# Performance work log

Measured on AMD Instinct MI355X. Metric: run time of the kernel, lower is better.

The kernel has to match this reference:

```python
"""Hybrid bidirectional encoder trunk: DEPTH layers, each with two parallel token mixers
(windowed GQA with sink logits, differential attention) merged by per-channel sigmoid
gates, followed by a gated MLP with a centred depthwise convolution.

Inputs:  x (BATCH, SEQ, D_MODEL) float32 plus per-layer parameters stacked on a leading
         DEPTH axis and one T5 relative-position bias table (N_BUCKETS, HA + HB) shared by
         all layers.
Output:  (BATCH, SEQ, D_MODEL)
"""
import math
import jax, jax.numpy as jnp
from jax import lax
import numpy as np

D_MODEL = 1024
BATCH = 8
SEQ = 2048
DEPTH = 4

HEAD_DIM = 64
HA = 8
KV_A = 2
G_A = HA // KV_A
HB = 4
WA = HA * HEAD_DIM
WB = HB * 2 * HEAD_DIM
WINDOW = 128
BLK = 128
QBLK = 128
N_BUCKETS = 32
MAX_DIST = 128
D_FF = 2816
CONV_WIDTH = 3
EPS = 1e-6
QA_W, KA_W, VA_W = WA, KV_A * HEAD_DIM, KV_A * HEAD_DIM
QB_W, KB_W, VB_W = HB * 2 * HEAD_DIM, HB * 2 * HEAD_DIM, HB * 2 * HEAD_DIM
IN_W = QA_W + KA_W + VA_W + QB_W + KB_W + VB_W


def rms_norm(x, g):
    xf = x.astype(jnp.float32)
    y = xf * lax.rsqrt(jnp.mean(xf * xf, axis=-1, keepdims=True) + EPS)
    return (y * g.astype(jnp.float32)).astype(x.dtype)


def t5_bucket(rel):
    """Bidirectional T5 bucket of relative position rel = key_pos - query_pos (int32)."""
    half = N_BUCKETS // 2
    max_exact = half // 2
    ret = jnp.where(rel > 0, half, 0)
    n = jnp.abs(rel)
    nf = jnp.maximum(n, 1).astype(jnp.float32)
    large = max_exact + (jnp.log(nf / max_exact) / math.log(MAX_DIST / max_exact)
                         * (half - max_exact)).astype(jnp.int32)
    large = jnp.minimum(large, half - 1)
    return ret + jnp.where(n < max_exact, n, large)


def windowed_gqa(q, k, v, sink, bias_tab):
    """q (B,S,HA,hd), k/v (B,S,KV_A,hd), sink (HA,), bias_tab (N_BUCKETS,HA) -> (B,S,WA)."""
    B, S = q.shape[0], q.shape[1]
    nb = S // BLK
    qb = q.reshape(B, nb, BLK, KV_A, G_A, HEAD_DIM)

    def band(t):
        tp = jnp.pad(t, ((0, 0), (BLK, BLK), (0, 0), (0, 0))).reshape(B, nb + 2, BLK, KV_A, HEAD_DIM)
        return jnp.concatenate([tp[:, :-2], tp[:, 1:-1], tp[:, 2:]], axis=2)

    kw, vw = band(k), band(v)
    s = jnp.einsum('bnqkgd,bnskd->bnkgqs', qb, kw).astype(jnp.float32) * (HEAD_DIM ** -0.5)
    rel = jnp.arange(3 * BLK)[None, :] - BLK - jnp.arange(BLK)[:, None]
    kpos = (jnp.arange(nb)[:, None] - 1) * BLK + jnp.arange(3 * BLK)[None, :]
    valid = (jnp.abs(rel) <= WINDOW)[None] & ((kpos >= 0) & (kpos < S))[:, None, :]
    bias = bias_tab[t5_bucket(rel)].astype(jnp.float32).transpose(2, 0, 1)
    s = s + bias.reshape(KV_A, G_A, BLK, 3 * BLK)
    s = jnp.where(valid[None, :, None, None], s, -jnp.inf)
    sink_col = jnp.broadcast_to(sink.astype(jnp.float32).reshape(1, 1, KV_A, G_A, 1, 1),
                                s.shape[:-1] + (1,))
    p = jax.nn.softmax(jnp.concatenate([s, sink_col], axis=-1), axis=-1)[..., :-1]
    o = jnp.einsum('bnkgqs,bnskd->bnqkgd', p.astype(v.dtype), vw)
    return o.reshape(B, S, WA)


def diff_attention(q, k, v, lam, lam_init, subln_g, bias_tab):
    """q/k (B,S,HB,2,hd), v (B,S,HB,2hd), lam scalar, bias_tab (N_BUCKETS,HB) -> (B,S,WB)."""
    B, S = q.shape[0], q.shape[1]
    nb = S // QBLK
    qblocks = q.reshape(B, nb, QBLK, HB, 2, HEAD_DIM).transpose(1, 0, 2, 3, 4, 5)
    kpos = jnp.arange(S)

    def one_block(args):
        qb, i = args
        qpos = i * QBLK + jnp.arange(QBLK)
        bias = bias_tab[t5_bucket(kpos[None, :] - qpos[:, None])].astype(jnp.float32)
        bias = bias.transpose(2, 0, 1)
        s = jnp.einsum('bqhcd,bkhcd->bhcqk', qb, k).astype(jnp.float32) * (HEAD_DIM ** -0.5)
        p = jax.nn.softmax(s + bias[None, :, None], axis=-1)
        a = p[:, :, 0] - lam * p[:, :, 1]
        return jnp.einsum('bhqk,bkhe->bqhe', a.astype(v.dtype), v)

    o = lax.map(one_block, (qblocks, jnp.arange(nb)))
    o = o.transpose(1, 0, 2, 3, 4).reshape(B, S, HB, 2 * HEAD_DIM)
    o = rms_norm(o, subln_g) * (1.0 - lam_init)
    return o.reshape(B, S, WB)


def dwconv_centred(u, w, b):
    """u (B,S,C), w (CONV_WIDTH,C), b (C,): centred depthwise conv over positions."""
    S = u.shape[1]
    pad = CONV_WIDTH // 2
    up = jnp.pad(u, ((0, 0), (pad, pad), (0, 0)))
    out = b
    for j in range(CONV_WIDTH):
        out = out + up[:, j:j + S] * w[j]
    return out


def setup_inputs(seed: int = 0) -> dict:
    key = jax.random.key(seed)
    ks = jax.random.split(key, 24)
    f32 = jnp.float32
    nrm = lambda k, shape, s: jax.random.normal(k, shape, f32) * s
    L, D = DEPTH, D_MODEL
    return {
        "x": nrm(ks[0], (BATCH, SEQ, D), 1.0),
        "ln1_g": 1.0 + nrm(ks[1], (L, D), 0.02),
        "w_in": nrm(ks[2], (L, D, IN_W), D ** -0.5),
        "qn_a": 1.0 + nrm(ks[3], (L, HEAD_DIM), 0.02),
        "kn_a": 1.0 + nrm(ks[4], (L, HEAD_DIM), 0.02),
        "sink": nrm(ks[5], (L, HA), 0.5),
        "qn_b": 1.0 + nrm(ks[6], (L, HEAD_DIM), 0.02),
        "kn_b": 1.0 + nrm(ks[7], (L, HEAD_DIM), 0.02),
        "lam_q1": nrm(ks[8], (L, HEAD_DIM), 0.1),
        "lam_k1": nrm(ks[9], (L, HEAD_DIM), 0.1),
        "lam_q2": nrm(ks[10], (L, HEAD_DIM), 0.1),
        "lam_k2": nrm(ks[11], (L, HEAD_DIM), 0.1),
        "subln_g": 1.0 + nrm(ks[12], (L, 2 * HEAD_DIM), 0.02),
        "rel_bias": nrm(ks[13], (N_BUCKETS, HA + HB), 0.5),
        "w_gate": nrm(ks[14], (L, D, 2 * D), D ** -0.5),
        "b_gate": nrm(ks[15], (L, 2 * D), 0.02),
        "w_a_proj": nrm(ks[16], (L, WA, D), WA ** -0.5),
        "w_b_proj": nrm(ks[17], (L, WB, D), WB ** -0.5),
        "w_o": nrm(ks[18], (L, D, D), D ** -0.5),
        "ln2_g": 1.0 + nrm(ks[19], (L, D), 0.02),
        "w_up": nrm(ks[20], (L, D, 2 * D_FF), D ** -0.5),
        "conv_w": nrm(ks[21], (L, CONV_WIDTH, 2 * D_FF), CONV_WIDTH ** -0.5),
        "conv_b": nrm(ks[22], (L, 2 * D_FF), 0.02),
        "w_down": nrm(ks[23], (L, D_FF, D), D_FF ** -0.5),
    }


def reference(x, ln1_g, w_in, qn_a, kn_a, sink, qn_b, kn_b, lam_q1, lam_k1, lam_q2, lam_k2,
              subln_g, rel_bias, w_gate, b_gate, w_a_proj, w_b_proj, w_o, ln2_g, w_up,
              conv_w, conv_b, w_down):
    B, S, D = x.shape
    bias_a, bias_b = rel_bias[:, :HA], rel_bias[:, HA:]
    cuts = np.cumsum([QA_W, KA_W, VA_W, QB_W, KB_W]).tolist()
    for l in range(DEPTH):
        h = rms_norm(x, ln1_g[l])
        z = h @ w_in[l]
        zqa, zka, zva, zqb, zkb, zvb = jnp.split(z, cuts, axis=-1)
        q_a = rms_norm(zqa.reshape(B, S, HA, HEAD_DIM), qn_a[l])
        k_a = rms_norm(zka.reshape(B, S, KV_A, HEAD_DIM), kn_a[l])
        v_a = zva.reshape(B, S, KV_A, HEAD_DIM)
        o_a = windowed_gqa(q_a, k_a, v_a, sink[l], bias_a)
        q_b = rms_norm(zqb.reshape(B, S, HB, 2, HEAD_DIM), qn_b[l])
        k_b = rms_norm(zkb.reshape(B, S, HB, 2, HEAD_DIM), kn_b[l])
        v_b = zvb.reshape(B, S, HB, 2 * HEAD_DIM)
        lam_init = 0.8 - 0.6 * math.exp(-0.3 * l)
        lam = (jnp.exp(jnp.sum(lam_q1[l].astype(jnp.float32) * lam_k1[l].astype(jnp.float32)))
               - jnp.exp(jnp.sum(lam_q2[l].astype(jnp.float32) * lam_k2[l].astype(jnp.float32)))
               + lam_init)
        o_b = diff_attention(q_b, k_b, v_b, lam, lam_init, subln_g[l], bias_b)
        gates = jax.nn.sigmoid(h @ w_gate[l] + b_gate[l])
        g_a, g_b = gates[..., :D], gates[..., D:]
        mix = g_a * (o_a @ w_a_proj[l]) + g_b * (o_b @ w_b_proj[l])
        x = x + mix @ w_o[l]
        h2 = rms_norm(x, ln2_g[l])
        u = dwconv_centred(h2 @ w_up[l], conv_w[l], conv_b[l])
        val, gate = u[..., :D_FF], u[..., D_FF:]
        x = x + (jax.nn.silu(gate) * val) @ w_down[l]
    return x
```

## Files before the change

kernel.hip:

```cpp
#include <hip/hip_runtime.h>
#include <cstdio>
#include <cstdint>
#include <cmath>
#define MK_EDUP 0

namespace nv {
typedef unsigned short bf16;
constexpr int D = 1024, B = 8, S = 2048, T = B * S, L = 4;
constexpr int HA = 8, KVA = 2, HB = 4, HD = 64;
constexpr int INW = 2304, GW = 2048, ZG = INW + GW;
constexpr int FF = 2816, FF2 = 2 * FF;
constexpr int C_QA = 0, C_KA = 512, C_VA = 640, C_QB = 768, C_KB = 1280, C_VB = 1792, C_G = 2304;
constexpr float EPS = 1e-6f;
constexpr float LOG2E = 1.4426950408889634f;
constexpr float C2 = 0.125f * LOG2E;

__device__ __forceinline__ float bf2f(bf16 v) { return __uint_as_float(((unsigned)v) << 16); }
__device__ __forceinline__ bf16 f2bf(float f) { unsigned u = __float_as_uint(f); return (bf16)((u + 0x7fffu + ((u >> 16) & 1u)) >> 16); }
__device__ __forceinline__ float ldf(const float* p) { return *p; }
__device__ __forceinline__ float ldf(const bf16* p) { return bf2f(*p); }

__device__ __forceinline__ int t5_bucket(int rel) {
    const int n = rel < 0 ? -rel : rel; int v;
    if (n < 8) v = n; else if (n < 12) v = 8; else if (n < 16) v = 9; else if (n < 23) v = 10; else if (n < 32) v = 11;
    else if (n < 46) v = 12; else if (n < 64) v = 13; else if (n < 91) v = 14; else v = 15;
    return (rel > 0 ? 16 : 0) + v;
}
__device__ __forceinline__ float ss16(const float* ss, int t) { const float4* p = (const float4*)(ss + (size_t)t * 16); const float4 a = p[0], b = p[1], c = p[2], d = p[3];
    return ((a.x + a.y) + (a.z + a.w)) + ((b.x + b.y) + (b.z + b.w)) + ((c.x + c.y) + (c.z + c.w)) + ((d.x + d.y) + (d.z + d.w)); }
__device__ __forceinline__ float ss16_q(const float* ss, int t, int fq) { const float4 a = *(const float4*)(ss + (size_t)t * 16 + 4 * fq); float s = (a.x + a.y) + (a.z + a.w); s += __shfl_xor(s, 16); s += __shfl_xor(s, 32); return s; }
__device__ __forceinline__ void ss16_store(float* ss, int t, float s, int lane) { if (lane < 16) ss[(size_t)t * 16 + lane] = lane == 0 ? s : 0.f; }
__device__ __forceinline__ float wave_sum(float v) {
#pragma unroll
    for (int o = 1; o < 64; o <<= 1) v += __shfl_xor(v, o);
    return v;
}
__device__ __forceinline__ float wave_max(float v) {
#pragma unroll
    for (int o = 1; o < 64; o <<= 1) v = fmaxf(v, __shfl_xor(v, o));
    return v;
}

template <typename TA>
__global__ void __launch_bounds__(256) n_gemm(const TA* __restrict__ A, int lda, const float* __restrict__ gk, const float* __restrict__ W, int ldw, float* __restrict__ C, int ldc, int K) {
    __shared__ float As[16][68];
    __shared__ float Ws[16][64];
    const int tid = threadIdx.x, tx = tid & 15, ty = tid >> 4;
    const int m0 = blockIdx.y * 64, n0 = blockIdx.x * 64;
    float acc[4][4];
#pragma unroll
    for (int i = 0; i < 4; ++i)
#pragma unroll
        for (int j = 0; j < 4; ++j) acc[i][j] = 0.f;
    for (int k0 = 0; k0 < K; k0 += 16) {
#pragma unroll
        for (int i = 0; i < 4; ++i) { const int e = tid + i * 256, r = e >> 4, c = e & 15; float v = ldf(A + (size_t)(m0 + r) * lda + k0 + c); if (gk) v *= gk[k0 + c]; As[c][r] = v; }
#pragma unroll
        for (int i = 0; i < 4; ++i) { const int e = tid + i * 256, r = e >> 6, c = e & 63; Ws[r][c] = W[(size_t)(k0 + r) * ldw + n0 + c]; }
        __syncthreads();
#pragma unroll
        for (int kk = 0; kk < 16; ++kk) {
            float a[4], b[4];
#pragma unroll
            for (int i = 0; i < 4; ++i) { a[i] = As[kk][ty * 4 + i]; b[i] = Ws[kk][tx * 4 + i]; }
#pragma unroll
            for (int i = 0; i < 4; ++i)
#pragma unroll
                for (int j = 0; j < 4; ++j) acc[i][j] += a[i] * b[j];
        }
        __syncthreads();
    }
#pragma unroll
    for (int i = 0; i < 4; ++i)
#pragma unroll
        for (int j = 0; j < 4; ++j) C[(size_t)(m0 + ty * 4 + i) * ldc + n0 + tx * 4 + j] = acc[i][j];
}

__global__ void __launch_bounds__(256) n_init_x(const float* __restrict__ x, float* __restrict__ xf, bf16* __restrict__ xb, float* __restrict__ ss) {
    const int row = blockIdx.x * 4 + (threadIdx.x >> 6), lane = threadIdx.x & 63;
    float s = 0.f;
    for (int c = lane; c < D; c += 64) { const float v = x[(size_t)row * D + c]; xf[(size_t)row * D + c] = v; xb[(size_t)row * D + c] = f2bf(v); s += v * v; }
    s = wave_sum(s);
    ss16_store(ss, row, s, lane);
}

__global__ void __launch_bounds__(256) n_post_in(const float* __restrict__ Z, const float* __restrict__ ss, const float* __restrict__ qn_a, const float* __restrict__ kn_a,
                                                 const float* __restrict__ qn_b, const float* __restrict__ kn_b, bf16* __restrict__ zg, int row0) {
    const int r = blockIdx.x, t = row0 + r, wave = threadIdx.x >> 6, lane = threadIdx.x & 63;
    const float rs = rsqrtf(ss16(ss, t) * (1.0f / D) + EPS);
    for (int g = wave; g < INW / 64; g += 4) {
        float v = Z[(size_t)r * INW + g * 64 + lane] * rs;
        const float* gain = nullptr; float sc = 1.f;
        if (g < 8) { gain = qn_a; sc = C2; } else if (g < 10) { gain = kn_a; } else if (g < 12) { } else if (g < 20) { gain = qn_b; sc = C2; } else if (g < 28) { gain = kn_b; }
        if (gain) { const float q = wave_sum(v * v); v = v * rsqrtf(q * (1.0f / 64.0f) + EPS) * gain[lane] * sc; }
        zg[(size_t)t * ZG + g * 64 + lane] = f2bf(v);
    }
}
__global__ void __launch_bounds__(256) n_post_gate(const float* __restrict__ G, const float* __restrict__ ss, const float* __restrict__ bg, bf16* __restrict__ zg, int row0) {
    const int r = blockIdx.x, t = row0 + r;
    const float rs = rsqrtf(ss16(ss, t) * (1.0f / D) + EPS);
    for (int c = threadIdx.x; c < GW; c += 256) { const float v = G[(size_t)r * GW + c] * rs + bg[c]; zg[(size_t)t * ZG + C_G + c] = f2bf(1.0f / (1.0f + __expf(-v))); }
}

__global__ void __launch_bounds__(64) n_attn_a(bf16* __restrict__ zg, const float* __restrict__ sink, const float* __restrict__ rel_bias) {
    __shared__ float qs[64]; __shared__ float ps[5 * 64];
    const int t = blockIdx.x, h = blockIdx.y, lane = threadIdx.x, b = t / S, s = t % S, kv = h >> 2;
    qs[lane] = bf2f(zg[(size_t)t * ZG + C_QA + h * 64 + lane]);
    __syncthreads();
    const int j0 = s - 128;
    float sc[5]; float m = sink[h] * LOG2E;
#pragma unroll
    for (int i = 0; i < 5; ++i) {
        const int jj = i * 64 + lane, j = j0 + jj; float v = -1e30f;
        if (jj <= 256 && j >= 0 && j < S) {
            const bf16* kp = zg + (size_t)(b * S + j) * ZG + C_KA + kv * 64; float d = 0.f;
            for (int e = 0; e < 64; ++e) d += qs[e] * bf2f(kp[e]);
            v = d + rel_bias[t5_bucket(j - s) * 12 + h] * LOG2E;
        }
        sc[i] = v; m = fmaxf(m, v);
    }
    m = wave_max(m);
    float l = 0.f;
#pragma unroll
    for (int i = 0; i < 5; ++i) { const float p = (sc[i] > -1e29f) ? exp2f(sc[i] - m) : 0.f; ps[i * 64 + lane] = p; l += p; }
    l = wave_sum(l) + exp2f(sink[h] * LOG2E - m);
    __syncthreads();
    float o = 0.f;
    for (int jj = 0; jj <= 256; ++jj) { const int j = j0 + jj; if (j >= 0 && j < S) o += ps[jj] * bf2f(zg[(size_t)(b * S + j) * ZG + C_VA + kv * 64 + lane]); }
    zg[(size_t)t * ZG + C_QA + h * 64 + lane] = f2bf(o / l);
}

__global__ void __launch_bounds__(256) n_attn_b(bf16* __restrict__ zg, const float* __restrict__ rel_bias, const float* __restrict__ lq1, const float* __restrict__ lk1,
                                               const float* __restrict__ lq2, const float* __restrict__ lk2, const float* __restrict__ subg, float lam_init) {
    __shared__ float qs[128]; __shared__ float av[S]; __shared__ float s1s[S]; __shared__ float red[8]; __shared__ float osum[256];
    const int t = blockIdx.x, h = blockIdx.y, tid = threadIdx.x, lane = tid & 63, wave = tid >> 6, b = t / S, s = t % S;
    if (tid < 128) qs[tid] = bf2f(zg[(size_t)t * ZG + C_QB + h * 128 + tid]);
    float d1 = wave_sum(lq1[lane] * lk1[lane]), d2 = wave_sum(lq2[lane] * lk2[lane]);
    const float lam = __expf(d1) - __expf(d2) + lam_init;
    __syncthreads();
    float m0 = -1e30f, m1 = -1e30f;
#pragma unroll 1
    for (int i = 0; i < 8; ++i) {
        const int j = i * 256 + tid; const bf16* kp = zg + (size_t)(b * S + j) * ZG + C_KB + h * 128; float a0 = 0.f, a1 = 0.f;
#pragma unroll 8
        for (int e = 0; e < 64; ++e) { a0 += qs[e] * bf2f(kp[e]); a1 += qs[64 + e] * bf2f(kp[64 + e]); }
        const float bi = rel_bias[t5_bucket(j - s) * 12 + 8 + h] * LOG2E;
        a0 += bi; a1 += bi; av[j] = a0; s1s[j] = a1; m0 = fmaxf(m0, a0); m1 = fmaxf(m1, a1);
    }
    m0 = wave_max(m0); m1 = wave_max(m1);
    if (lane == 0) { red[wave] = m0; red[4 + wave] = m1; }
    __syncthreads();
    m0 = fmaxf(fmaxf(red[0], red[1]), fmaxf(red[2], red[3])); m1 = fmaxf(fmaxf(red[4], red[5]), fmaxf(red[6], red[7]));
    __syncthreads();
    float l0 = 0.f, l1 = 0.f;
#pragma unroll 1
    for (int i = 0; i < 8; ++i) { const int j = i * 256 + tid; const float p0 = exp2f(av[j] - m0), p1 = exp2f(s1s[j] - m1); av[j] = p0; s1s[j] = p1; l0 += p0; l1 += p1; }
    l0 = wave_sum(l0); l1 = wave_sum(l1);
    if (lane == 0) { red[wave] = l0; red[4 + wave] = l1; }
    __syncthreads();
    l0 = (red[0] + red[1]) + (red[2] + red[3]); l1 = (red[4] + red[5]) + (red[6] + red[7]);
#pragma unroll 1
    for (int i = 0; i < 8; ++i) { const int j = i * 256 + tid; av[j] = av[j] / l0 - lam * (s1s[j] / l1); }
    __syncthreads();
    const int e = tid & 127, half = tid >> 7; float o = 0.f;
    for (int j = half * 1024; j < half * 1024 + 1024; ++j) o += av[j] * bf2f(zg[(size_t)(b * S + j) * ZG + C_VB + h * 128 + e]);
    osum[tid] = o;
    __syncthreads();
    float ov = 0.f, q = 0.f;
    if (tid < 128) { ov = osum[tid] + osum[tid + 128]; q = ov * ov; }
    q = wave_sum(q);
    __syncthreads();
    if (lane == 0) red[wave] = q;
    __syncthreads();
    const float qq = red[0] + red[1];
    if (tid < 128) zg[(size_t)t * ZG + C_QB + h * 128 + tid] = f2bf(ov * rsqrtf(qq * (1.0f / 128.0f) + EPS) * subg[tid] * (1.0f - lam_init));
}

__global__ void __launch_bounds__(256) n_post_mix(const float* __restrict__ PA, const float* __restrict__ PB, const bf16* __restrict__ zg, bf16* __restrict__ mix, int row0) {
    const int r = blockIdx.x, t = row0 + r;
    for (int c = threadIdx.x; c < D; c += 256) {
        const float ga = bf2f(zg[(size_t)t * ZG + C_G + c]), gb = bf2f(zg[(size_t)t * ZG + C_G + D + c]);
        mix[(size_t)t * D + c] = f2bf(ga * PA[(size_t)r * D + c] + gb * PB[(size_t)r * D + c]);
    }
}
__global__ void __launch_bounds__(256) n_post_res(const float* __restrict__ tmp, float* __restrict__ xf, bf16* __restrict__ xb, float* __restrict__ ss_out, int row0) {
    __shared__ float red[4];
    const int r = blockIdx.x, t = row0 + r, lane = threadIdx.x & 63, wave = threadIdx.x >> 6; float s = 0.f;
    for (int c = threadIdx.x; c < D; c += 256) { const float v = xf[(size_t)t * D + c] + tmp[(size_t)r * D + c]; xf[(size_t)t * D + c] = v; xb[(size_t)t * D + c] = f2bf(v); s += v * v; }
    s = wave_sum(s); if (lane == 0) red[wave] = s;
    __syncthreads();
    if (ss_out) ss16_store(ss_out, t, (red[0] + red[1]) + (red[2] + red[3]), threadIdx.x);
}
constexpr int HW = FF / 2;
__global__ void __launch_bounds__(256) n_post_conv(const float* __restrict__ U, const float* __restrict__ ss, const float* __restrict__ cw, const float* __restrict__ cb, bf16* __restrict__ a, int row0, int j0) {
    const int r = blockIdx.x, t = row0 + r;
    const float rs1 = rsqrtf(ss16(ss, t) * (1.0f / D) + EPS);
    const float rs0 = r > 0 ? rsqrtf(ss16(ss, t - 1) * (1.0f / D) + EPS) : 0.f;
    const float rs2 = r < S - 1 ? rsqrtf(ss16(ss, t + 1) * (1.0f / D) + EPS) : 0.f;
    for (int j = threadIdx.x; j < HW; j += 256) {
        float u[2];
#pragma unroll
        for (int gsel = 0; gsel < 2; ++gsel) {
            const int col = gsel * FF + j0 + j, uc = gsel * HW + j;
            const float y1 = U[(size_t)r * (2 * HW) + uc] * rs1;
            const float y0 = r > 0 ? U[(size_t)(r - 1) * (2 * HW) + uc] * rs0 : 0.f;
            const float y2 = r < S - 1 ? U[(size_t)(r + 1) * (2 * HW) + uc] * rs2 : 0.f;
            u[gsel] = cb[col] + cw[col] * y0 + cw[FF2 + col] * y1 + cw[2 * FF2 + col] * y2;
        }
        const float sg = u[1] / (1.0f + __expf(-u[1]));
        a[(size_t)t * FF + j0 + j] = f2bf(sg * u[0]);
    }
}
__global__ void __launch_bounds__(256) n_rowss(const float* __restrict__ xf, float* __restrict__ ss_out) {
    const int row = blockIdx.x * 4 + (threadIdx.x >> 6), lane = threadIdx.x & 63; float s = 0.f;
    for (int c = lane; c < D; c += 64) { const float v = xf[(size_t)row * D + c]; s += v * v; }
    s = wave_sum(s); ss16_store(ss_out, row, s, lane);
}
}


namespace pg8 {
using namespace nv;
#define PG8_LAS __attribute__((address_space(3)))
typedef unsigned short bf16_t;
typedef short bf16x8 __attribute__((ext_vector_type(8)));
typedef float f32x4 __attribute__((ext_vector_type(4)));
typedef unsigned u32x4 __attribute__((ext_vector_type(4)));
typedef unsigned u32x2 __attribute__((ext_vector_type(2)));
constexpr int BM = 256, BK = 64, HALF = 128, HTB = HALF * BK * 2  , STAGE_BYTES = 8 * HTB, NXCD = 8, WGM = 8;
constexpr int XOFF = 131072 + 1024;

__host__ __device__ __forceinline__ int lds_byte(int r, int c) { const int st = (r >> 4) * 2 + (c >> 5), rr = r & 15, cc = c & 31, ob = rr * 64 + cc * 2; return st * 1024 + (ob ^ (((ob >> 9) & 1) << 5)); }
__host__ __device__ __forceinline__ void stage_rc(int b, int& R, int& C) { const int st = b / 1024, sb = b % 1024, swz = sb ^ (((sb >> 9) & 1) << 5); R = (st >> 1) * 16 + swz / 64; C = (st & 1) * 32 + (swz % 64) / 2; }
__host__ __device__ __forceinline__ int perm32(int rho) { const int n = rho >> 4, i = rho & 15; return 8 * (i >> 2) + 4 * n + (i & 3); }

struct Unit { int pm, pn, z; };
typedef float f32x2 __attribute__((ext_vector_type(2))); typedef __bf16 bf16x2_t __attribute__((ext_vector_type(2)));
__device__ __forceinline__ unsigned cvt_pk_bf16(float lo, float hi) { f32x2 v = {lo, hi}; bf16x2_t b = __builtin_convertvector(v, bf16x2_t); return __builtin_bit_cast(unsigned, b); }
__device__ __forceinline__ float bflo(unsigned w) { return __uint_as_float(w << 16); }
__device__ __forceinline__ float bfhi(unsigned w) { return __uint_as_float(w & 0xffff0000u); }

struct SchedStd {
    int nM, nN, nwg, G, c, fix, one, opm, opn; const char* A; const char* Bt; size_t at, bt;
    __device__ void init(const void* A_, int lda, const void* Bt_, int K, int M, int N, int G_, int c_) { fix = 0; one = 0; opm = 0; opn = 0; nM = M / BM; nN = N / BM; nwg = nM * nN; G = G_; c = c_; A = (const char*)A_; Bt = (const char*)Bt_; at = (size_t)BM * lda * 2; bt = (size_t)BM * K * 2; }
    __device__ bool next(int i, Unit& u) const {
        if (one) { if (i > 0) return false; u.pm = opm; u.pn = opn; u.z = 0; return true; }
        const long L = (long)i * G + c; if (L >= nwg) return false;
        int wgid = (int)L; { const int q = nwg / NXCD, r = nwg % NXCD, xcd = wgid % NXCD, off = wgid / NXCD; wgid = (xcd < r ? xcd * (q + 1) : r * (q + 1) + (xcd - r) * q) + off; }
        const int nig = WGM * nN, gid = wgid / nig, fm = gid * WGM, gsz = (nM - fm) < WGM ? (nM - fm) : WGM;
        u.pm = fm + ((wgid % nig) % gsz); u.pn = (wgid % nig) / gsz; u.z = 0; if (fix) { u.pm = 0; u.pn = 0; } return true;
    }
    __device__ __forceinline__ const char* aptr(const Unit& u) const { return A + (size_t)u.pm * at; }
    __device__ __forceinline__ const char* bptr(const Unit& u) const { return Bt + (size_t)u.pn * bt; }
    __device__ __forceinline__ void a_ready(const Unit&) const {}
    __device__ __forceinline__ void done(const Unit&) const {}
};
struct SchedMix {
    SchedStd b; const char* A1; const char* Bt1;
    __device__ bool next(int i, Unit& u) const { if (!b.next(i >> 1, u)) return false; u.z = i & 1; return true; }
    __device__ __forceinline__ const char* aptr(const Unit& u) const { return (u.z ? A1 : b.A) + (size_t)u.pm * b.at; }
    __device__ __forceinline__ const char* bptr(const Unit& u) const { return (u.z ? Bt1 : b.Bt) + (size_t)u.pn * b.bt; }
    __device__ __forceinline__ void a_ready(const Unit&) const {}
    __device__ __forceinline__ void done(const Unit&) const {}
};
struct SchedDown {
    SchedStd b; const float* yb; const float* cw; const float* cb; bf16_t* a;
    __device__ bool next(int i, Unit& u) const { return b.next(i, u); }
    __device__ __forceinline__ const char* aptr(const Unit& u) const { return b.aptr(u); }
    __device__ __forceinline__ const char* bptr(const Unit& u) const { return b.bptr(u); }
    __device__ __forceinline__ void a_ready(const Unit& u) const {
        const int pm = u.pm;
        if (yb)
        for (int idx = threadIdx.x; idx < 2 * FF; idx += 512) {
            const int which = idx >= FF ? 1 : 0, j = idx - which * FF;
            float uv[2];
#pragma unroll
            for (int gs = 0; gs < 2; ++gs) {
                const int col = gs * FF + j; float y0, y1, y2;
                if (which == 0) { y0 = (pm & 7) ? yb[((size_t)(pm - 1) * 4 + 3) * FF2 + col] : 0.f; y1 = yb[((size_t)pm * 4 + 0) * FF2 + col]; y2 = yb[((size_t)pm * 4 + 1) * FF2 + col]; }
                else { y0 = yb[((size_t)pm * 4 + 2) * FF2 + col]; y1 = yb[((size_t)pm * 4 + 3) * FF2 + col]; y2 = ((pm & 7) != 7) ? yb[((size_t)(pm + 1) * 4 + 0) * FF2 + col] : 0.f; }
                uv[gs] = cb[col] + cw[col] * y0 + cw[FF2 + col] * y1 + cw[2 * FF2 + col] * y2;
            }
            const float sg = uv[1] * __builtin_amdgcn_rcpf(1.0f + __builtin_amdgcn_exp2f(-uv[1] * LOG2E));
            a[(size_t)(pm * BM + which * 255) * FF + j] = f2bf(sg * uv[0]);
        }
        asm volatile("s_waitcnt vmcnt(0)" ::: "memory");
        __builtin_amdgcn_s_barrier();
        asm volatile("" ::: "memory");
    }
    __device__ __forceinline__ void done(const Unit&) const {}
};

struct EpiIn {
    static constexpr bool PERM = true, AFTER_DRAIN = false;
    __device__ static constexpr bool zero_after(const Unit&) { return true; }
    bf16_t* zg; const float* ss; const float *qn_a, *kn_a, *qn_b, *kn_b, *bg; int dup;
    __device__ __forceinline__ void operator()(f32x4 (&acc)[2][2][4][2], const Unit& u, int wr, int wc, int fr, int fq, PG8_LAS unsigned char*) const {
#pragma unroll
        for (int rep_ = 0; rep_ <= ((MK_EDUP & 2) ? 1 : 0); ++rep_) {
        if (rep_) {
#pragma unroll
            for (int ai = 0; ai < 2; ++ai)
#pragma unroll
                for (int bj = 0; bj < 2; ++bj)
#pragma unroll
                    for (int m = 0; m < 4; ++m)
#pragma unroll
                        for (int n = 0; n < 2; ++n) asm volatile("" : "+v"(acc[ai][bj][m][n]) :: "memory");
        }
        const int g = u.pn * 4 + wc, colb = u.pn * BM + wc * 64 + 8 * fq;
        const float* gain = nullptr; float sc = 1.f; int mode = 0;
        if (g < 8) { gain = qn_a; sc = C2; mode = 1; } else if (g < 10) { gain = kn_a; mode = 1; } else if (g < 12) { mode = 0; } else if (g < 20) { gain = qn_b; sc = C2; mode = 1; }
        else if (g < 28) { gain = kn_b; mode = 1; } else if (g < 36) { mode = 0; } else { mode = 2; }
        float rsv[2][4];
#pragma unroll
        for (int ai = 0; ai < 2; ++ai)
#pragma unroll
            for (int m = 0; m < 4; ++m) rsv[ai][m] = rsqrtf(ss16_q(ss, u.pm * BM + ai * HALF + wr * 64 + m * 16 + fr, fq) * (1.0f / D) + EPS);
        f32x4 gv[2][2];
#pragma unroll
        for (int bj = 0; bj < 2; ++bj)
#pragma unroll
            for (int n = 0; n < 2; ++n) {
                if (mode == 1) gv[bj][n] = *(const f32x4*)(gain + 32 * bj + 8 * fq + 4 * n) * sc;
                else if (mode == 2) gv[bj][n] = *(const f32x4*)(bg + (colb - C_G) + 32 * bj + 4 * n);
                else gv[bj][n] = (f32x4){1.f, 1.f, 1.f, 1.f};
            }
#pragma unroll
        for (int ai = 0; ai < 2; ++ai)
#pragma unroll
            for (int m = 0; m < 4; ++m) {
                const int row = u.pm * BM + ai * HALF + wr * 64 + m * 16 + fr;
                const float rs = rsv[ai][m];
                f32x4 v[2][2];
#pragma unroll
                for (int bj = 0; bj < 2; ++bj)
#pragma unroll
                    for (int n = 0; n < 2; ++n) v[bj][n] = acc[ai][bj][m][n] * rs;
                if (mode == 1) {
                    float q = 0.f;
#pragma unroll
                    for (int bj = 0; bj < 2; ++bj)
#pragma unroll
                        for (int n = 0; n < 2; ++n) { const f32x4 x = v[bj][n]; q += (x[0] * x[0] + x[1] * x[1]) + (x[2] * x[2] + x[3] * x[3]); }
                    q += __shfl_xor(q, 16); q += __shfl_xor(q, 32);
                    const float r2 = rsqrtf(q * (1.0f / 64.0f) + EPS);
#pragma unroll
                    for (int bj = 0; bj < 2; ++bj)
#pragma unroll
                        for (int n = 0; n < 2; ++n) v[bj][n] = v[bj][n] * r2 * gv[bj][n];
                } else if (mode == 2) {
#pragma unroll
                    for (int bj = 0; bj < 2; ++bj)
#pragma unroll
                        for (int n = 0; n < 2; ++n) { f32x4 x = v[bj][n] + gv[bj][n];
#pragma unroll
                            for (int e = 0; e < 4; ++e) x[e] = __builtin_fmaxf(__builtin_amdgcn_rcpf(1.0f + __builtin_amdgcn_exp2f(-x[e] * LOG2E)), 9.5367431640625e-07f);
                            v[bj][n] = x; }
                }
                bf16_t* rowp = zg + (size_t)row * ZG + colb;
#pragma unroll
                for (int bj = 0; bj < 2; ++bj) { u32x4 w; w.x = cvt_pk_bf16(v[bj][0][0], v[bj][0][1]); w.y = cvt_pk_bf16(v[bj][0][2], v[bj][0][3]); w.z = cvt_pk_bf16(v[bj][1][0], v[bj][1][1]); w.w = cvt_pk_bf16(v[bj][1][2], v[bj][1][3]);
                    *(u32x4*)(rowp + 32 * bj) = w; }
            }
        }
    }
};
struct EpiMix {
    static constexpr bool PERM = true, AFTER_DRAIN = false;
    __device__ static bool zero_after(const Unit& u) { return u.z != 0; }
    const bf16_t* zg; bf16_t* mix;
    __device__ __forceinline__ void operator()(f32x4 (&acc)[2][2][4][2], const Unit& u, int wr, int wc, int fr, int fq, PG8_LAS unsigned char*) const {
        const int col0 = u.pn * BM + wc * 32 + 8 * fq;
#pragma unroll
        for (int ai = 0; ai < 2; ++ai) {
            u32x4 gbv[4][2], gav[4][2];
#pragma unroll
            for (int m = 0; m < 4; ++m)
#pragma unroll
                for (int bj = 0; bj < 2; ++bj) { const size_t go = (size_t)(u.pm * BM + ai * HALF + wr * 64 + m * 16 + fr) * ZG + C_G + col0 + bj * HALF;
                    gbv[m][bj] = *(const u32x4*)(zg + go + D); if (u.z == 0) gav[m][bj] = *(const u32x4*)(zg + go); else gav[m][bj] = (u32x4){0u, 0u, 0u, 0u}; }
#pragma unroll
            for (int m = 0; m < 4; ++m) {
                const int row = u.pm * BM + ai * HALF + wr * 64 + m * 16 + fr;
#pragma unroll
                for (int bj = 0; bj < 2; ++bj) {
                    const int col = col0 + bj * HALF;
                    const u32x4 gb = gbv[m][bj];
                    if (u.z == 0) {
                        const u32x4 ga = gav[m][bj];
                        f32x4 r0, r1;
                        r0[0] = bflo(ga.x) * __builtin_amdgcn_rcpf(bflo(gb.x)); r0[1] = bfhi(ga.x) * __builtin_amdgcn_rcpf(bfhi(gb.x)); r0[2] = bflo(ga.y) * __builtin_amdgcn_rcpf(bflo(gb.y)); r0[3] = bfhi(ga.y) * __builtin_amdgcn_rcpf(bfhi(gb.y));
                        r1[0] = bflo(ga.z) * __builtin_amdgcn_rcpf(bflo(gb.z)); r1[1] = bfhi(ga.z) * __builtin_amdgcn_rcpf(bfhi(gb.z)); r1[2] = bflo(ga.w) * __builtin_amdgcn_rcpf(bflo(gb.w)); r1[3] = bfhi(ga.w) * __builtin_amdgcn_rcpf(bfhi(gb.w));
                        acc[ai][bj][m][0] *= r0; acc[ai][bj][m][1] *= r1;
                    } else {
                        const f32x4 v0 = acc[ai][bj][m][0] * (f32x4){bflo(gb.x), bfhi(gb.x), bflo(gb.y), bfhi(gb.y)}, v1 = acc[ai][bj][m][1] * (f32x4){bflo(gb.z), bfhi(gb.z), bflo(gb.w), bfhi(gb.w)};
                        u32x4 w; w.x = cvt_pk_bf16(v0[0], v0[1]); w.y = cvt_pk_bf16(v0[2], v0[3]); w.z = cvt_pk_bf16(v1[0], v1[1]); w.w = cvt_pk_bf16(v1[2], v1[3]);
                        *(u32x4*)(mix + (size_t)row * D + col) = w;
                    }
                }
            }
            asm volatile("" ::: "memory");
        }
    }
};
struct EpiRes {
    static constexpr bool PERM = false, AFTER_DRAIN = false;
    __device__ static constexpr bool zero_after(const Unit&) { return true; }
    const float* base; float* xf; bf16_t* xb; float* ssn;
    __device__ __forceinline__ void operator()(f32x4 (&acc)[2][2][4][2], const Unit& u, int wr, int wc, int fr, int fq, PG8_LAS unsigned char*) const {
        const int col0 = u.pn * BM + wc * 32 + 4 * fq;
#pragma unroll
        for (int ai = 0; ai < 2; ++ai)
#pragma unroll
            for (int m = 0; m < 4; ++m) {
                const int row = u.pm * BM + ai * HALF + wr * 64 + m * 16 + fr; const size_t off = (size_t)row * D + col0; float q = 0.f;
#pragma unroll
                for (int bj = 0; bj < 2; ++bj)
#pragma unroll
                    for (int n = 0; n < 2; ++n) { const f32x4 bs = *(const f32x4*)(base + off + bj * HALF + n * 16); const f32x4 o = bs + acc[ai][bj][m][n];
                        *(f32x4*)(xf + off + bj * HALF + n * 16) = o; q += (o[0] * o[0] + o[1] * o[1]) + (o[2] * o[2] + o[3] * o[3]);
                        if (xb) { u32x2 w; w.x = cvt_pk_bf16(o[0], o[1]); w.y = cvt_pk_bf16(o[2], o[3]); *(u32x2*)(xb + off + bj * HALF + n * 16) = w; } }
                if (ssn) { q += __shfl_xor(q, 16); q += __shfl_xor(q, 32); if (fq == 0) ssn[(size_t)row * 16 + u.pn * 4 + wc] = q; }
                if (m == 3) asm volatile("" ::: "memory");
            }
    }
};
#define DPPF(oldv, src, ctrl, bc) __int_as_float(__builtin_amdgcn_update_dpp(__float_as_int(oldv), __float_as_int(src), (ctrl), 0xF, 0xF, (bc)))
struct EpiUp {
    static constexpr bool PERM = true, AFTER_DRAIN = false;
    __device__ static constexpr bool zero_after(const Unit&) { return true; }
    bf16_t* a; const float* ss; const float* cw; const float* cb; float* yb; int dup;
    __device__ __forceinline__ void operator()(f32x4 (&acc)[2][2][4][2], const Unit& u, int wr, int wc, int fr, int fq, PG8_LAS unsigned char* lds) const {
        const int wid = wr * 4 + wc;
        PG8_LAS float* X = (PG8_LAS float*)(lds + XOFF);
        float rsv[2][4];
#pragma unroll
        for (int ai = 0; ai < 2; ++ai)
#pragma unroll
            for (int m = 0; m < 4; ++m) rsv[ai][m] = rsqrtf(ss16_q(ss, u.pm * BM + ai * HALF + wr * 64 + m * 16 + fr, fq) * (1.0f / D) + EPS);
#pragma unroll
        for (int ai = 0; ai < 2; ++ai)
#pragma unroll
            for (int m = 0; m < 4; ++m) {
#pragma unroll
                for (int bj = 0; bj < 2; ++bj)
#pragma unroll
                    for (int n = 0; n < 2; ++n) acc[ai][bj][m][n] *= rsv[ai][m];
            }
#pragma unroll
        for (int ai = 0; ai < 2; ++ai) {
            if (fr == 0) {
#pragma unroll
                for (int bj = 0; bj < 2; ++bj)
#pragma unroll
                    for (int n = 0; n < 2; ++n) *(PG8_LAS f32x4*)(X + ((wid * 2 + ai) * 2 + 0) * 64 + 32 * bj + 8 * fq + 4 * n) = acc[ai][bj][0][n];
            }
            if (fr == 15) {
#pragma unroll
                for (int bj = 0; bj < 2; ++bj)
#pragma unroll
                    for (int n = 0; n < 2; ++n) *(PG8_LAS f32x4*)(X + ((wid * 2 + ai) * 2 + 1) * 64 + 32 * bj + 8 * fq + 4 * n) = acc[ai][bj][3][n];
            }
        }
        {
            const int ccol = u.pn * 128 + wc * 32 + 8 * fq;
            if (wr == 0 && fr < 2) {
#pragma unroll
                for (int bj = 0; bj < 2; ++bj)
#pragma unroll
                    for (int n = 0; n < 2; ++n) *(f32x4*)(yb + ((size_t)u.pm * 4 + fr) * FF2 + bj * FF + ccol + 4 * n) = acc[0][bj][0][n];
            }
            if (wr == 1 && fr >= 14) {
#pragma unroll
                for (int bj = 0; bj < 2; ++bj)
#pragma unroll
                    for (int n = 0; n < 2; ++n) *(f32x4*)(yb + ((size_t)u.pm * 4 + 2 + (fr - 14)) * FF2 + bj * FF + ccol + 4 * n) = acc[1][bj][3][n];
            }
        }
        asm volatile("s_waitcnt lgkmcnt(0)" ::: "memory"); __builtin_amdgcn_s_barrier(); asm volatile("" ::: "memory");
#pragma unroll
        for (int rep_ = 0; rep_ <= ((MK_EDUP & 1) ? 1 : 0); ++rep_) {
        if (rep_) {
#pragma unroll
            for (int ai = 0; ai < 2; ++ai)
#pragma unroll
                for (int bj = 0; bj < 2; ++bj)
#pragma unroll
                    for (int m = 0; m < 4; ++m)
#pragma unroll
                        for (int n = 0; n < 2; ++n) asm volatile("" : "+v"(acc[ai][bj][m][n]) :: "memory");
        }
#pragma unroll
        for (int n = 0; n < 2; ++n) {
            const int ccol = u.pn * 128 + wc * 32 + 8 * fq + 4 * n;
            f32x4 w0[2], w1[2], w2[2], bb[2];
#pragma unroll
            for (int bj = 0; bj < 2; ++bj) { w0[bj] = *(const f32x4*)(cw + bj * FF + ccol); w1[bj] = *(const f32x4*)(cw + FF2 + bj * FF + ccol); w2[bj] = *(const f32x4*)(cw + 2 * FF2 + bj * FF + ccol); bb[bj] = *(const f32x4*)(cb + bj * FF + ccol); }
#pragma unroll
            for (int ai = 0; ai < 2; ++ai) {
                const int pw = wr ? wid - 4 : wid + 4, pai = wr ? ai : 0;
                const int nw = wr ? wid - 4 : wid + 4, nai = wr ? 1 : ai;
                f32x4 xp[2], xn[2];
#pragma unroll
                for (int bj = 0; bj < 2; ++bj) { xp[bj] = *(PG8_LAS f32x4*)(X + ((pw * 2 + pai) * 2 + 1) * 64 + 32 * bj + 8 * fq + 4 * n); xn[bj] = *(PG8_LAS f32x4*)(X + ((nw * 2 + nai) * 2 + 0) * 64 + 32 * bj + 8 * fq + 4 * n); }
#pragma unroll
                for (int m = 0; m < 4; ++m) {
                    const int trow = ai * HALF + wr * 64 + m * 16 + fr;
                    float uv[2][4];
#pragma unroll
                    for (int bj = 0; bj < 2; ++bj)
#pragma unroll
                        for (int e = 0; e < 4; ++e) {
                            const float cur = acc[ai][bj][m][n][e];
                            float rp, rn;
                            if (m > 0) rp = DPPF(0.f, acc[ai][bj][m > 0 ? m - 1 : 0][n][e], 0x121, true); else rp = xp[bj][e];
                            if (m < 3) rn = DPPF(0.f, acc[ai][bj][m < 3 ? m + 1 : 3][n][e], 0x12F, true); else rn = xn[bj][e];
                            const float prev = DPPF(rp, cur, 0x111, false), next = DPPF(rn, cur, 0x101, false);
                            uv[bj][e] = bb[bj][e] + w0[bj][e] * prev + w1[bj][e] * cur + w2[bj][e] * next;
                        }
                    f32x4 o;
#pragma unroll
                    for (int e = 0; e < 4; ++e) o[e] = uv[0][e] * uv[1][e] * __builtin_amdgcn_rcpf(1.0f + __builtin_amdgcn_exp2f(-uv[1][e] * LOG2E));
                    u32x2 w; w.x = cvt_pk_bf16(o[0], o[1]); w.y = cvt_pk_bf16(o[2], o[3]);
                    if (trow != 0 && trow != 255) *(u32x2*)(a + (size_t)(u.pm * BM + trow) * FF + ccol) = w;
                    asm volatile("" ::: "memory");
                }
            }
        }
        }
    }
};

template <class Epi, class Sched, bool ALIGN_EPI = false, bool SP2 = false>
__device__ __forceinline__ void gemm_phase(PG8_LAS unsigned char* lds, const int K, const int lda, const Sched& S, const Epi& E) {
    int tid_ = threadIdx.x; asm volatile("" : "+v"(tid_));
    const int tid = tid_, wid = __builtin_amdgcn_readfirstlane(tid >> 6), lane = tid & 63, wr = wid >> 2, wc = wid & 3, fr = lane & 15, fq = lane >> 4;
    const int nt = K / BK;
    unsigned voffA[2], voffB[2];
#pragma unroll
    for (int i = 0; i < 2; ++i) { int R, C; stage_rc(tid * 16 + i * 8192, R, C); const int Rb = Epi::PERM ? ((R & ~31) + perm32(R & 31)) : R;
        voffA[i] = (unsigned)(R * lda + C) * 2u; voffB[i] = (unsigned)(Rb * K + C) * 2u; }
    const size_t kstep = (size_t)(BK * 2);
    const size_t hstepB = (size_t)HALF * K * 2;
    const size_t hstepA = (size_t)HALF * lda * 2;
    const unsigned ldsw = (unsigned)wid * 1024u;
    const int aoff = lds_byte(wr * 64 + fr, fq * 8), boff = lds_byte(wc * 32 + fr, fq * 8);
#define PG8_SA(b, h) (((b) * 2 + (h)) * HTB)
#define PG8_SB(b, h) ((4 + (b) * 2 + (h)) * HTB)
#define PG8_STAGE(bufoff, gbase, voff) do { _Pragma("unroll") for (int _i = 0; _i < 2; ++_i) \
        __builtin_amdgcn_global_load_lds((const unsigned*)((const char*)(gbase) + (voff)[_i]), (PG8_LAS unsigned*)(lds + (bufoff) + ldsw + _i * 8192), 16, 0, 0); } while (0)
#define PG8_LDA(dst, b, h) do { _Pragma("unroll") for (int m = 0; m < 4; ++m) _Pragma("unroll") for (int k = 0; k < 2; ++k) dst[m][k] = *(const PG8_LAS bf16x8*)(lds + PG8_SA(b, h) + aoff + m * 2048 + k * 1024); } while (0)
#define PG8_LDB(dst, b, h) do { _Pragma("unroll") for (int n = 0; n < 2; ++n) _Pragma("unroll") for (int k = 0; k < 2; ++k) dst[n][k] = *(const PG8_LAS bf16x8*)(lds + PG8_SB(b, h) + boff + n * 2048 + k * 1024); } while (0)
#define PG8_MMA(ai, bj, At, Bt) do { __builtin_amdgcn_s_setprio(1); _Pragma("unroll") for (int m = 0; m < 4; ++m) _Pragma("unroll") for (int n = 0; n < 2; ++n) _Pragma("unroll") for (int k = 0; k < 2; ++k) \
        acc[ai][bj][m][n] = __builtin_amdgcn_mfma_f32_16x16x32_bf16(Bt[n][k], At[m][k], acc[ai][bj][m][n], 0, 0, 0); __builtin_amdgcn_s_setprio(0); } while (0)
#define PG8_WAIT_V(n) asm volatile("s_waitcnt vmcnt(" #n ")" ::: "memory")
#define PG8_WAIT_L(n) asm volatile("s_waitcnt lgkmcnt(" #n ")" ::: "memory")
#define PG8_BAR __builtin_amdgcn_s_barrier()
#define PG8_SCHED __builtin_amdgcn_sched_barrier(0)
    Unit cur, nxt; int ui = 0;
    if (!S.next(0, cur)) return;
    f32x4 acc[2][2][4][2];
#pragma unroll
    for (int a = 0; a < 2; ++a)
#pragma unroll
        for (int b = 0; b < 2; ++b)
#pragma unroll
            for (int m = 0; m < 4; ++m)
#pragma unroll
                for (int n = 0; n < 2; ++n) acc[a][b][m][n] = (f32x4){0.f, 0.f, 0.f, 0.f};
    bf16x8 At[4][2], B0[2][2], B1[2][2];
    const char* cA = S.aptr(cur); const char* cB = S.bptr(cur);
    S.a_ready(cur);
    if constexpr (SP2) {
        PG8_STAGE(PG8_SB(0, 0), cB, voffB); PG8_STAGE(PG8_SB(0, 1), cB + hstepB, voffB); PG8_STAGE(PG8_SA(0, 0), cA, voffA); PG8_STAGE(PG8_SA(0, 1), cA + hstepA, voffA);
        if (wr == 1) PG8_BAR;
        PG8_WAIT_V(2); PG8_BAR;
        PG8_STAGE(PG8_SB(1, 0), cB + kstep, voffB); PG8_STAGE(PG8_SA(1, 0), cA + kstep, voffA); PG8_STAGE(PG8_SB(1, 1), cB + hstepB + kstep, voffB);
        PG8_WAIT_V(6); PG8_BAR;
    } else {
        PG8_STAGE(PG8_SB(0, 0), cB, voffB); PG8_STAGE(PG8_SA(0, 0), cA, voffA); PG8_STAGE(PG8_SB(0, 1), cB + hstepB, voffB); PG8_STAGE(PG8_SA(0, 1), cA + hstepA, voffA);
        if (wr == 1) PG8_BAR;
        PG8_WAIT_V(4); PG8_BAR;
        PG8_STAGE(PG8_SB(1, 0), cB + kstep, voffB); PG8_STAGE(PG8_SA(1, 0), cA + kstep, voffA); PG8_STAGE(PG8_SB(1, 1), cB + hstepB + kstep, voffB);
        PG8_WAIT_V(6); PG8_BAR;
    }
    for (;;) {
        const bool has_next = S.next(ui + 1, nxt);
        const char* nA = has_next ? S.aptr(nxt) : cA; const char* nB = has_next ? S.bptr(nxt) : cB;
        for (int t = 0; t < nt; t += 2) {
            const bool last = (t == nt - 2);
            const char* a1 = cA + (size_t)(t + 1) * kstep;
            const char* a2 = last ? nA : cA + (size_t)(t + 2) * kstep; const char* b2 = last ? nB : cB + (size_t)(t + 2) * kstep;
            const char* a3 = a2 + kstep; const char* b3 = b2 + kstep;
            if (last && has_next) S.a_ready(nxt);
            if constexpr (SP2) {
            PG8_LDB(B0, 0, 0); PG8_LDB(B1, 0, 1); PG8_SCHED; PG8_LDA(At, 0, 0); PG8_STAGE(PG8_SA(1, 1), a1 + hstepA, voffA);
            PG8_WAIT_V(8); PG8_WAIT_L(0); PG8_BAR; PG8_MMA(0, 0, At, B0); PG8_MMA(0, 1, At, B1); PG8_BAR; PG8_SCHED;
            PG8_LDA(At, 0, 1); PG8_STAGE(PG8_SB(0, 0), b2, voffB); PG8_STAGE(PG8_SB(0, 1), b2 + hstepB, voffB); PG8_STAGE(PG8_SA(0, 0), a2, voffA);
            PG8_WAIT_V(8); PG8_WAIT_L(0); PG8_BAR; PG8_MMA(1, 0, At, B0); PG8_MMA(1, 1, At, B1); PG8_BAR; PG8_SCHED;
            PG8_LDB(B0, 1, 0); PG8_LDB(B1, 1, 1); PG8_SCHED; PG8_LDA(At, 1, 0); PG8_STAGE(PG8_SA(0, 1), a2 + hstepA, voffA);
            PG8_WAIT_V(8); PG8_WAIT_L(0); PG8_BAR; PG8_MMA(0, 0, At, B0); PG8_MMA(0, 1, At, B1); PG8_BAR; PG8_SCHED;
            PG8_LDA(At, 1, 1); PG8_STAGE(PG8_SB(1, 0), b3, voffB); PG8_STAGE(PG8_SB(1, 1), b3 + hstepB, voffB); PG8_STAGE(PG8_SA(1, 0), a3, voffA);
            PG8_WAIT_V(8); PG8_WAIT_L(0); PG8_BAR; PG8_MMA(1, 0, At, B0); PG8_MMA(1, 1, At, B1); PG8_BAR; PG8_SCHED;
            } else {
            PG8_LDB(B0, 0, 0); PG8_SCHED; PG8_LDA(At, 0, 0); PG8_STAGE(PG8_SA(1, 1), a1 + hstepA, voffA);
            PG8_WAIT_L(8); PG8_BAR; PG8_WAIT_L(0); PG8_MMA(0, 0, At, B0); PG8_BAR; PG8_SCHED;
            PG8_LDB(B1, 0, 1); PG8_STAGE(PG8_SB(0, 0), b2, voffB);
            PG8_BAR; PG8_WAIT_L(0); PG8_MMA(0, 1, At, B1); PG8_BAR;
            PG8_LDA(At, 0, 1); PG8_STAGE(PG8_SA(0, 0), a2, voffA);
            PG8_BAR; PG8_WAIT_L(0); PG8_MMA(1, 0, At, B0); PG8_BAR; PG8_SCHED;
            PG8_STAGE(PG8_SB(0, 1), b2 + hstepB, voffB);
            PG8_WAIT_V(6); PG8_BAR; PG8_MMA(1, 1, At, B1); PG8_BAR;
            PG8_LDB(B0, 1, 0); PG8_SCHED; PG8_LDA(At, 1, 0); PG8_STAGE(PG8_SA(0, 1), a2 + hstepA, voffA);
            PG8_WAIT_L(8); PG8_BAR; PG8_WAIT_L(0); PG8_MMA(0, 0, At, B0); PG8_BAR; PG8_SCHED;
            PG8_LDB(B1, 1, 1); PG8_STAGE(PG8_SB(1, 0), b3, voffB);
            PG8_BAR; PG8_WAIT_L(0); PG8_MMA(0, 1, At, B1); PG8_BAR;
            PG8_LDA(At, 1, 1); PG8_STAGE(PG8_SA(1, 0), a3, voffA);
            PG8_BAR; PG8_WAIT_L(0); PG8_MMA(1, 0, At, B0); PG8_BAR; PG8_SCHED;
            PG8_STAGE(PG8_SB(1, 1), b3 + hstepB, voffB);
            PG8_WAIT_V(6); PG8_BAR; PG8_MMA(1, 1, At, B1); PG8_BAR;
            }
        }
        if constexpr (ALIGN_EPI) { if (wr == 0) PG8_BAR; }
        if constexpr (!Epi::AFTER_DRAIN) { E(acc, cur, wr, wc, fr, fq, lds); S.done(cur); }
        if (!has_next) break;
        if (Epi::zero_after(cur)) {
#pragma unroll
        for (int a = 0; a < 2; ++a)
#pragma unroll
            for (int b = 0; b < 2; ++b)
#pragma unroll
                for (int m = 0; m < 4; ++m)
#pragma unroll
                    for (int n = 0; n < 2; ++n) acc[a][b][m][n] = (f32x4){0.f, 0.f, 0.f, 0.f};
        }
        cur = nxt; cA = nA; cB = nB; ++ui;
        if constexpr (ALIGN_EPI) { if (wr == 1) PG8_BAR; }
    }
    PG8_WAIT_V(0);
    if constexpr (!ALIGN_EPI) { if (wr == 0) PG8_BAR; }
    PG8_BAR;
    if constexpr (Epi::AFTER_DRAIN) { E.fused(acc, cur, wr, wc, fr, fq, lds, wid, lane); S.done(cur); }
#undef PG8_SA
#undef PG8_SB
#undef PG8_STAGE
#undef PG8_LDA
#undef PG8_LDB
#undef PG8_MMA
#undef PG8_WAIT_V
#undef PG8_WAIT_L
#undef PG8_BAR
#undef PG8_SCHED
}
}

namespace att {
using namespace nv;
#define ALAS __attribute__((address_space(3)))
typedef short bf16x8 __attribute__((ext_vector_type(8)));
typedef short s16x4 __attribute__((ext_vector_type(4)));
typedef float f32x16 __attribute__((ext_vector_type(16)));
typedef float f32x4 __attribute__((ext_vector_type(4)));
typedef unsigned u32x4 __attribute__((ext_vector_type(4)));
typedef unsigned u32x2 __attribute__((ext_vector_type(2)));
typedef short v4i16_t __attribute__((ext_vector_type(4)));
typedef float f32x2_t __attribute__((ext_vector_type(2))); typedef __bf16 bf16x2_t __attribute__((ext_vector_type(2)));
constexpr int LUT_OFF = 98304, LUT_STRIDE = 520, GT_OFF = LUT_OFF + 12 * LUT_STRIDE * 4;
static_assert(GT_OFF + 512 <= 131072, "attention tables inside the ring region");
constexpr float NEG = -30000.f, THR = 6.f;
__device__ __forceinline__ unsigned cvtpk(float lo, float hi) { f32x2_t v = {lo, hi}; bf16x2_t b = __builtin_convertvector(v, bf16x2_t); return __builtin_bit_cast(unsigned, b); }
__device__ __forceinline__ s16x4 vtr(ALAS const unsigned char* p) { return __builtin_bit_cast(s16x4, __builtin_amdgcn_ds_read_tr16_b64_v4i16((ALAS v4i16_t*)p)); }
__device__ __forceinline__ void glds16(const void* gsrc, unsigned lds_dst) { unsigned keep;
    asm volatile("s_mov_b32 %0, m0\n\ts_mov_b32 m0, %2\n\ts_nop 0\n\tglobal_load_lds_dwordx4 %1, off\n\ts_mov_b32 m0, %0" : "=&s"(keep) : "v"(gsrc), "s"(lds_dst) : "memory"); }
__device__ __forceinline__ float swap_add(float v) { auto rr = __builtin_amdgcn_permlane32_swap(__float_as_uint(v), __float_as_uint(v), false, false); return __uint_as_float(rr[0]) + __uint_as_float(rr[1]); }
__device__ __forceinline__ float swap_max(float v) { auto rr = __builtin_amdgcn_permlane32_swap(__float_as_uint(v), __float_as_uint(v), false, false); return fmaxf(__uint_as_float(rr[0]), __uint_as_float(rr[1])); }
#define MX3(a, b, c) __builtin_fmaxf(__builtin_fmaxf((a), (b)), (c))

__device__ __forceinline__ void attn_tables(ALAS unsigned char* lds, const float* __restrict__ lutg, const float* __restrict__ subg, float osc) {
    int tid = threadIdx.x; asm volatile("" : "+v"(tid));
    ALAS float* lut = (ALAS float*)(lds + LUT_OFF); ALAS float* gt = (ALAS float*)(lds + GT_OFF);
    for (int i = tid; i < 12 * LUT_STRIDE; i += 512) lut[i] = lutg[i];
    if (tid < 128) gt[tid] = subg[tid] * osc;
    __syncthreads();
}
template <bool ISB, int VAR = 0>
__device__ __forceinline__ void attn_unit(ALAS unsigned char* lds, bf16* zg, const float* __restrict__ lutg, int b, int hsel, int q0, const float* __restrict__ sinkp, float lam, float osc, const float* __restrict__ subg, bf16* odry) {
    int tid_ = threadIdx.x; asm volatile("" : "+v"(tid_));
    const int tid = tid_, lane = tid & 63, r32 = lane & 31, hi = lane >> 5; const int wid = __builtin_amdgcn_readfirstlane(tid >> 6);
    constexpr int NDV = ISB ? 4 : 2, BUF = ISB ? 32768 : 16384, VOFF = ISB ? 16384 : 8192;
    const int map = ISB ? (wid >> 2) : 0, qsub = ISB ? (wid & 3) : (wid & 1), gsel = ISB ? 0 : (wid >> 1);
    const int head = ISB ? hsel : hsel * 4 + gsel;
    const int qrow0 = q0 + 32 * qsub;
    const int qcol = ISB ? (C_QB + head * 128 + map * 64) : (C_QA + head * 64);
    const int kcol = ISB ? (C_KB + head * 128) : (C_KA + hsel * 64);
    const int vcol = ISB ? (C_VB + head * 128) : (C_VA + hsel * 64);
    const size_t rowbase = (size_t)b * S;
    int kt0 = 0, kt1 = S / 64;
    if (!ISB) { kt0 = q0 / 64 - 2; if (kt0 < 0) kt0 = 0; kt1 = q0 / 64 + 3; if (kt1 > S / 64) kt1 = S / 64; }
    const int nt = kt1 - kt0;
    ALAS float* lut = (ALAS float*)(lds + LUT_OFF) + (ISB ? 8 + head : hsel * 4 + gsel) * LUT_STRIDE;
    ALAS float* gt = (ALAS float*)(lds + GT_OFF);
    const float sink2 = ISB ? 0.f : sinkp[head] * LOG2E;
    bf16x8 qr[4];
    { const bf16* qp = zg + (rowbase + qrow0 + r32) * ZG + qcol + hi * 8;
#pragma unroll
      for (int d0 = 0; d0 < 4; ++d0) qr[d0] = *(const bf16x8*)(qp + d0 * 16); }
    const unsigned lds0 = (unsigned)(size_t)lds;
    const bf16* kp_[2]; const bf16* vp_[2];
#pragma unroll
    for (int i_ = 0; i_ < 2; ++i_) { const int p_ = ISB ? wid * 2 + i_ : wid;
        kp_[i_] = zg + (rowbase + (size_t)kt0 * 64 + lane) * ZG + kcol + (ISB ? (p_ >> 3) * 64 + (p_ & 7) * 8 : wid * 8);
        vp_[i_] = zg + (rowbase + (size_t)kt0 * 64 + 16 * (p_ & 3) + (lane >> 2)) * ZG + vcol + 32 * (p_ >> 2) + 8 * (lane & 3); }
#define ATT_ISSUE(bo) do { \
        _Pragma("unroll") for (int i_ = 0; i_ < (ISB ? 2 : 1); ++i_) { const int p_ = ISB ? wid * 2 + i_ : wid; \
            glds16(kp_[i_], (unsigned)__builtin_amdgcn_readfirstlane((int)(lds0 + (bo) + p_ * 1024))); \
            glds16(vp_[i_], (unsigned)__builtin_amdgcn_readfirstlane((int)(lds0 + (bo) + VOFF + p_ * 1024))); \
            kp_[i_] += 64 * ZG; vp_[i_] += 64 * ZG; } } while (0)
#define ATT_SB() __builtin_amdgcn_sched_barrier(0)
    float mhat = 0.f, l = 0.f;
    f32x16 o[NDV];
#pragma unroll
    for (int d = 0; d < NDV; ++d)
#pragma unroll
        for (int r = 0; r < 16; ++r) o[d][r] = 0.f;
    const int kfo = (ISB ? map * 8192 : 0) + hi * 1024 + r32 * 16;
    const int vfo = VOFF + ((lane >> 4) & 1) * 32 + (lane & 3) * 8 + (4 * hi + ((lane & 15) >> 2)) * 64;
    u32x4 pw[4];
#define ATT_QK(P0, P1, t, so) do { const int kb_ = (t) * 64; float cf_ = 0.f; \
        if (ISB) { if (kb_ - qrow0 - 31 >= 91) cf_ = lut[256 + 128]; else if (kb_ + 63 - qrow0 <= -91) cf_ = lut[256 - 128]; } \
        const float c0_ = cf_ - mhat; f32x16 ci_; _Pragma("unroll") for (int r = 0; r < 16; ++r) ci_[r] = c0_; \
        ALAS const unsigned char* kp = lds + (so) + kfo; \
        P0 = __builtin_amdgcn_mfma_f32_32x32x16_bf16(*(ALAS const bf16x8*)(kp), qr[0], ci_, 0, 0, 0); \
        P1 = __builtin_amdgcn_mfma_f32_32x32x16_bf16(*(ALAS const bf16x8*)(kp + 512), qr[0], ci_, 0, 0, 0); \
        _Pragma("unroll") for (int d0 = 1; d0 < 4; ++d0) { \
            P0 = __builtin_amdgcn_mfma_f32_32x32x16_bf16(*(ALAS const bf16x8*)(kp + d0 * 2048), qr[d0], P0, 0, 0, 0); \
            P1 = __builtin_amdgcn_mfma_f32_32x32x16_bf16(*(ALAS const bf16x8*)(kp + d0 * 2048 + 512), qr[d0], P1, 0, 0, 0); } } while (0)
#define ATT_DECIDE(P0, P1, t, first) do { const int kb_ = (t) * 64; \
        if (!ISB || !((kb_ - qrow0 - 31 >= 91) || (kb_ + 63 - qrow0 <= -91))) { \
            ALAS const float* lp = lut + (kb_ - (qrow0 + r32) + 256 + 4 * hi); \
            _Pragma("unroll") for (int r = 0; r < 16; ++r) { P0[r] += lp[(r & 3) + 8 * (r >> 2)]; P1[r] += lp[32 + (r & 3) + 8 * (r >> 2)]; } } \
        float rm_; { float a = MX3(P0[0], P0[1], P1[0]), c = MX3(P0[2], P0[3], P1[1]); a = MX3(a, P1[2], P1[3]); \
            _Pragma("unroll") for (int r = 4; r < 16; r += 4) { a = MX3(a, P0[r], P0[r + 1]); c = MX3(c, P0[r + 2], P0[r + 3]); a = MX3(a, P1[r], P1[r + 1]); c = MX3(c, P1[r + 2], P1[r + 3]); } \
            rm_ = swap_max(__builtin_fmaxf(a, c)); } \
        if ((first) || __any(rm_ > THR)) { const float dl = (first) ? rm_ : __builtin_fmaxf(rm_, 0.f); mhat += dl; \
            _Pragma("unroll") for (int r = 0; r < 16; ++r) { P0[r] -= dl; P1[r] -= dl; } \
            if (!(first)) { const float f = __builtin_amdgcn_exp2f(-dl); l *= f; \
                _Pragma("unroll") for (int d = 0; d < NDV; ++d) _Pragma("unroll") for (int r = 0; r < 16; ++r) o[d][r] *= f; } } } while (0)
#define ATT_FINISH(P0, P1) do { float sacc = 0.f; \
        _Pragma("unroll") for (int r = 0; r < 16; ++r) { P0[r] = __builtin_amdgcn_exp2f(P0[r]); P1[r] = __builtin_amdgcn_exp2f(P1[r]); sacc += P0[r] + P1[r]; } \
        l += sacc; \
        pw[0] = (u32x4){cvtpk(P0[0], P0[1]), cvtpk(P0[2], P0[3]), cvtpk(P0[4], P0[5]), cvtpk(P0[6], P0[7])}; \
        pw[1] = (u32x4){cvtpk(P0[8], P0[9]), cvtpk(P0[10], P0[11]), cvtpk(P0[12], P0[13]), cvtpk(P0[14], P0[15])}; \
        pw[2] = (u32x4){cvtpk(P1[0], P1[1]), cvtpk(P1[2], P1[3]), cvtpk(P1[4], P1[5]), cvtpk(P1[6], P1[7])}; \
        pw[3] = (u32x4){cvtpk(P1[8], P1[9]), cvtpk(P1[10], P1[11]), cvtpk(P1[12], P1[13]), cvtpk(P1[14], P1[15])}; } while (0)
#define ATT_LDV(dst, d) do { _Pragma("unroll") for (int ks = 0; ks < 4; ++ks) { dst[2 * ks] = vtr(vp + (d) * 4096 + ks * 1024); dst[2 * ks + 1] = vtr(vp + (d) * 4096 + ks * 1024 + 512); } } while (0)
#define ATT_VF(src, ks) (bf16x8){src[2 * (ks)][0], src[2 * (ks)][1], src[2 * (ks)][2], src[2 * (ks)][3], src[2 * (ks) + 1][0], src[2 * (ks) + 1][1], src[2 * (ks) + 1][2], src[2 * (ks) + 1][3]}
#define ATT_PVD(src, d) do { __builtin_amdgcn_s_setprio(1); _Pragma("unroll") for (int ks = 0; ks < 4; ++ks) o[d] = __builtin_amdgcn_mfma_f32_32x32x16_bf16(ATT_VF(src, ks), __builtin_bit_cast(bf16x8, pw[ks]), o[d], 0, 0, 0); __builtin_amdgcn_s_setprio(0); } while (0)
#define ATT_PV(so) do { ALAS const unsigned char* vp = lds + (so) + vfo; s16x4 va[8], vb[8]; \
        ATT_LDV(va, 0); ATT_LDV(vb, 1); ATT_SB(); ATT_PVD(va, 0); ATT_SB(); \
        if (NDV == 4) { ATT_LDV(va, 2); ATT_SB(); ATT_PVD(vb, 1); ATT_SB(); ATT_LDV(vb, 3); ATT_SB(); ATT_PVD(va, 2); ATT_SB(); ATT_PVD(vb, 3); } \
        else { ATT_PVD(vb, 1); } } while (0)
#define ATT_SLOT(i) (ISB ? (((i) % 3) * BUF) : ((i) * BUF))
#define ATT_STEP(i, PC0, PC1, PP0, PP1) do { \
        if (ISB) { asm volatile("s_waitcnt vmcnt(0)" ::: "memory"); __syncthreads(); if ((i) + 1 < nt) ATT_ISSUE(ATT_SLOT((i) + 1)); } \
        ATT_QK(PC0, PC1, kt0 + (i), ATT_SLOT(i)); ATT_SB(); \
        ATT_FINISH(PP0, PP1); ATT_SB(); \
        ATT_PV(ATT_SLOT((i) - 1)); ATT_SB(); \
        ATT_DECIDE(PC0, PC1, kt0 + (i), false); ATT_SB(); } while (0)
    f32x16 pA0, pA1, pB0, pB1;
    if (ISB) { ATT_ISSUE(0); asm volatile("s_waitcnt vmcnt(0)" ::: "memory"); __syncthreads(); if (nt > 1) ATT_ISSUE(BUF); }
    else {
#pragma unroll 1
        for (int i = 0; i < nt; ++i) ATT_ISSUE(i * BUF);
        asm volatile("s_waitcnt vmcnt(0)" ::: "memory"); __syncthreads();
    }
    ATT_QK(pA0, pA1, kt0, 0); ATT_SB();
    ATT_DECIDE(pA0, pA1, kt0, true); ATT_SB();
    int i = 1;
#pragma unroll 1
    for (; i + 1 < nt; i += 2) {
        ATT_STEP(i, pB0, pB1, pA0, pA1);
        ATT_STEP(i + 1, pA0, pA1, pB0, pB1);
    }
    if (i < nt) {
        ATT_STEP(i, pB0, pB1, pA0, pA1);
        ATT_FINISH(pB0, pB1); ATT_SB(); ATT_PV(ATT_SLOT(nt - 1));
    } else {
        ATT_FINISH(pA0, pA1); ATT_SB(); ATT_PV(ATT_SLOT(nt - 1));
    }
#undef ATT_ISSUE
#undef ATT_SB
#undef ATT_QK
#undef ATT_DECIDE
#undef ATT_FINISH
#undef ATT_PV
#undef ATT_LDV
#undef ATT_VF
#undef ATT_PVD
#undef ATT_SLOT
#undef ATT_STEP
    l = swap_add(l);
    if (!ISB) l += __builtin_amdgcn_exp2f(sink2 - mhat);
    const float inv = 1.0f / l;
    constexpr int DVE = ISB ? 128 : 64, SPITCH = DVE * 2 + 8;
    bf16* obase = odry ? odry + (rowbase + qrow0) * D + (ISB ? (512 + head * 128) : (head * 64)) : zg + (rowbase + qrow0) * ZG + (ISB ? (C_QB + head * 128) : (C_QA + head * 64));
    const size_t opitch = odry ? D : ZG;
    ALAS unsigned char* stg = lds + (ISB ? qsub * 16384 : wid * 4608);
#define ATT_OUT() do { asm volatile("s_waitcnt lgkmcnt(0)" ::: "memory"); \
        constexpr int LPR = DVE / 8, RPI = 64 / LPR;   \
        _Pragma("unroll") for (int i_ = 0; i_ < 32 / RPI; ++i_) { const int row_ = i_ * RPI + lane / LPR, ch_ = lane % LPR; \
            const u32x2 a_ = *(ALAS const u32x2*)(stg + row_ * SPITCH + ch_ * 16), b_ = *(ALAS const u32x2*)(stg + row_ * SPITCH + ch_ * 16 + 8); \
            *(u32x4*)(obase + (size_t)row_ * opitch + ch_ * 8) = (u32x4){a_.x, a_.y, b_.x, b_.y}; } } while (0)
    if (ISB) {
        __syncthreads();
        ALAS float* cs = (ALAS float*)lds;
        if (map == 1) { const float sc = -lam * inv;
#pragma unroll
            for (int d = 0; d < NDV; ++d)
#pragma unroll
                for (int r = 0; r < 16; ++r) cs[(qsub * 64 + d * 16 + r) * 64 + lane] = o[d][r] * sc; }
        __syncthreads();
        if (map == 0) {
            float q = 0.f;
#pragma unroll
            for (int d = 0; d < NDV; ++d)
#pragma unroll
                for (int r = 0; r < 16; ++r) { const float v = o[d][r] * inv + cs[(qsub * 64 + d * 16 + r) * 64 + lane]; o[d][r] = v; q += v * v; }
            q = swap_add(q);
            const float rstd = rsqrtf(q * (1.0f / 128.0f) + EPS);
            asm volatile("s_waitcnt lgkmcnt(0)" ::: "memory");
#pragma unroll
            for (int d = 0; d < NDV; ++d)
#pragma unroll
                for (int g4 = 0; g4 < 4; ++g4) { const int dv0 = 32 * d + 8 * g4 + 4 * hi; const f32x4 gv = *(ALAS const f32x4*)(gt + dv0);
                    u32x2 w; w.x = cvtpk(o[d][4 * g4] * rstd * gv[0], o[d][4 * g4 + 1] * rstd * gv[1]); w.y = cvtpk(o[d][4 * g4 + 2] * rstd * gv[2], o[d][4 * g4 + 3] * rstd * gv[3]);
                    *(ALAS u32x2*)(stg + r32 * SPITCH + dv0 * 2) = w; }
            ATT_OUT();
        }
    } else {
        __syncthreads();
#pragma unroll
        for (int d = 0; d < NDV; ++d)
#pragma unroll
            for (int g4 = 0; g4 < 4; ++g4) { const int dv0 = 32 * d + 8 * g4 + 4 * hi;
                u32x2 w; w.x = cvtpk(o[d][4 * g4] * inv, o[d][4 * g4 + 1] * inv); w.y = cvtpk(o[d][4 * g4 + 2] * inv, o[d][4 * g4 + 3] * inv);
                *(ALAS u32x2*)(stg + r32 * SPITCH + dv0 * 2) = w; }
        ATT_OUT();
    }
#undef ATT_OUT
    __syncthreads();
}
#undef MX3
}

#ifndef MK_VAR
#define MK_VAR 0
#endif
namespace mk {
using namespace nv;
constexpr int NWAVES = 8;
constexpr size_t MiB = 1u << 20;
constexpr size_t WS_CTL = 0, CTL_ZERO_BYTES = 1 * MiB;
constexpr size_t WS_LUT = 512 * 1024;
constexpr size_t WS_SS = 1 * MiB;
constexpr size_t WS_XB = 6 * MiB;
constexpr size_t WS_ZG = 38 * MiB;
constexpr size_t WS_A = 38 * MiB;
constexpr size_t WS_YB = 126 * MiB;
constexpr size_t WS_MIX = 174 * MiB;
constexpr size_t WS_W = 206 * MiB;
constexpr size_t WL_IN = 0, WL_A = (size_t)ZG * D, WL_B = WL_A + (size_t)D * 512, WL_O = WL_B + (size_t)D * 512, WL_UP = WL_O + (size_t)D * D, WL_DN = WL_UP + (size_t)FF2 * D, WL_END = WL_DN + (size_t)D * FF;
constexpr size_t WS_TMPA = 322 * MiB, WS_TMPB = 344 * MiB;
constexpr size_t WS_END = 352 * MiB;
static_assert(WS_W + 4 * WL_END * 2 <= WS_TMPA && WS_YB + (size_t)64 * 4 * FF2 * 4 <= WS_MIX && WS_A + (size_t)T * FF * 2 <= WS_YB, "d_ws map");
constexpr int CW_Q = 2048;
constexpr int CW_BAR = 4096;
constexpr int N_PHASES = 1 + 6 * L;
constexpr int RING_OFF = 0, RING_BYTES = 131072, LDSCTL_OFF = RING_BYTES, MISC_OFF = LDSCTL_OFF + 320;
constexpr int LDS_BYTES = 147456;
static_assert(pg8::XOFF + 8192 <= LDS_BYTES && MISC_OFF + 128 <= pg8::XOFF, "LDS map");

#define GAS __attribute__((address_space(1)))
#define LAS __attribute__((address_space(3)))
typedef unsigned v4u __attribute__((ext_vector_type(4)));
typedef float f32x4 __attribute__((ext_vector_type(4)));
typedef GAS unsigned gu32;
#define RLX_AGENT __ATOMIC_RELAXED, __HIP_MEMORY_SCOPE_AGENT
#define LDS_WAIT() asm volatile("s_waitcnt lgkmcnt(0)" ::: "memory")
#define VM_WAIT() asm volatile("s_waitcnt vmcnt(0)" ::: "memory")
__device__ __forceinline__ unsigned f2bfu(float f) { unsigned u = __builtin_bit_cast(unsigned, f); return (u + 0x7fffu + ((u >> 16) & 1u)) >> 16; }
__device__ __forceinline__ unsigned pk2(float lo, float hi) { return f2bfu(lo) | (f2bfu(hi) << 16); }

#define XB_TMO      128
#define XB_XCNT(j)  (256  + 64 * (j))
#define XB_XSUB(j)  (1280 + 64 * (j))
#define XB_XGEN(j)  (2304 + 64 * (j))
#define XB_TOP      3328
#define XB_TOPGEN   3392
#define XCD_BAR_WORDS 3456
#define XB_SPIN_CAP (1u << 18)

__device__ __forceinline__ unsigned xb_ld(unsigned* p)              { return __hip_atomic_load(p, __ATOMIC_RELAXED, __HIP_MEMORY_SCOPE_AGENT); }
__device__ __forceinline__ unsigned xb_add(unsigned* p, unsigned v) { return __hip_atomic_fetch_add(p, v, __ATOMIC_RELAXED, __HIP_MEMORY_SCOPE_AGENT); }
__device__ __forceinline__ unsigned xb_xcc_id() { return (unsigned)__builtin_amdgcn_s_getreg((3 << 11) | 20) & 0xFu; }
#define XB_SPIN(cond, bar) do { unsigned _sp = 0; while (cond) { __builtin_amdgcn_s_sleep(1); \
    if ((++_sp & 255u) == 0u) { if (xb_ld(&(bar)[XB_TMO])) break; if (_sp > XB_SPIN_CAP) { atomicAdd(&(bar)[XB_TMO], 1u); break; } } } } while (0)

struct XcdBarrier {
    unsigned* bar; unsigned x;
    volatile LAS unsigned* st;
};

__device__ __forceinline__ XcdBarrier xcd_barrier_post(unsigned* bar, volatile LAS unsigned* st) {
    XcdBarrier b; b.bar = bar; b.x = xb_xcc_id(); b.st = st;
    if (threadIdx.x == 0) (void)xb_add(&bar[XB_XCNT(b.x)], 1u);
    return b;
}
__device__ __forceinline__ void xcd_barrier_complete(unsigned* bar, unsigned x, unsigned& nloc, unsigned& nx) {
    const unsigned G = gridDim.x * gridDim.y * gridDim.z;
    unsigned sum, cnt, mine, sp = 0u;
    for (;;) {
        sum = 0u; cnt = 0u; mine = 0u;
#pragma unroll
        for (unsigned j = 0; j < 16; ++j) { const unsigned c = xb_ld(&bar[XB_XCNT(j)]); sum += c; cnt += (c > 0u) ? 1u : 0u; mine = (j == x) ? c : mine; }
        if (sum == G) break;
        __builtin_amdgcn_s_sleep(1);
        if ((++sp & 255u) == 0u) { if (xb_ld(&bar[XB_TMO])) break; if (sp > XB_SPIN_CAP) { atomicAdd(&bar[XB_TMO], 1u); break; } }
    }
    nloc = mine > 0u ? mine : 1u; nx = cnt > 0u ? cnt : 1u;
}

__device__ __forceinline__ void xcd_barrier(const XcdBarrier& b) {
    asm volatile("s_waitcnt vmcnt(0)" ::: "memory");
    __syncthreads();
    if (threadIdx.x == 0) {
        unsigned* bar = b.bar;
        __builtin_amdgcn_s_waitcnt(0);
        unsigned nloc = b.st[0], nx = b.st[1];
        if (nloc == 0u) { xcd_barrier_complete(bar, b.x, nloc, nx); b.st[0] = nloc; b.st[1] = nx; }
        const unsigned old = xb_add(&bar[XB_XSUB(b.x)], 1u);
        const unsigned gen = old / nloc;
        if (old + 1u == (gen + 1u) * nloc) {
            __builtin_amdgcn_fence(__ATOMIC_RELEASE, "agent");
            asm volatile("s_waitcnt vmcnt(0)" ::: "memory");
            const unsigned og = xb_add(&bar[XB_TOP], 1u);
            const unsigned tg = og / nx;
            if (og + 1u == (tg + 1u) * nx) xb_add(&bar[XB_TOPGEN], 1u);
            else XB_SPIN(xb_ld(&bar[XB_TOPGEN]) == tg, bar);
            __builtin_amdgcn_fence(__ATOMIC_ACQUIRE, "agent");
            xb_add(&bar[XB_XGEN(b.x)], 1u);
            asm volatile("s_waitcnt vmcnt(0)" ::: "memory");
        } else {
            XB_SPIN(xb_ld(&bar[XB_XGEN(b.x)]) == gen, bar);
            __builtin_amdgcn_fence(__ATOMIC_ACQUIRE, "agent");
            asm volatile("s_waitcnt vmcnt(0)" ::: "memory");
        }
    }
    __syncthreads();
}


struct Args { const float* in[24]; float* out; unsigned char* ws; int ph_lo, ph_hi, li, pad; };

__device__ __forceinline__ void p0_transpose_item(const float* __restrict__ W, int ldw, int K, int k0, int n0, bf16* __restrict__ WT, int vrow0, const float* __restrict__ gain, LAS float* scr, int lane) {
    float v[32];
    const float* wp = W + (size_t)(k0 + (lane >> 5)) * ldw + n0 + (lane & 31);
#pragma unroll
    for (int i = 0; i < 32; ++i) v[i] = __builtin_nontemporal_load(wp + (size_t)(2 * i) * ldw);
    if (gain) {
#pragma unroll
        for (int i = 0; i < 32; ++i) v[i] *= gain[k0 + 2 * i + (lane >> 5)];
    }
#pragma unroll
    for (int i = 0; i < 32; ++i) scr[(2 * i + (lane >> 5)) * 33 + (lane & 31)] = v[i];
    LDS_WAIT(); asm volatile("" ::: "memory");
    const int c = lane & 7;
#pragma unroll
    for (int j = 0; j < 4; ++j) { const int n = (lane >> 3) + 8 * j; const LAS float* s = scr + (8 * c) * 33 + n;
        v4u o; o.x = pk2(s[0 * 33], s[1 * 33]); o.y = pk2(s[2 * 33], s[3 * 33]); o.z = pk2(s[4 * 33], s[5 * 33]); o.w = pk2(s[6 * 33], s[7 * 33]);
        *(GAS v4u*)(WT + (size_t)(vrow0 + n) * K + k0 + 8 * c) = o; }
    LDS_WAIT(); asm volatile("" ::: "memory");
}
__device__ __forceinline__ int vrow_in(int c) { const int pn = c >> 8, cr = c & 255, wc = cr >> 6, bj = (cr >> 5) & 1; return pn * 256 + bj * 128 + wc * 32; }
__device__ __forceinline__ int vrow_up(int c) { const int gs = c >= FF ? 1 : 0, cc = c - gs * FF, pn = cc >> 7, wc = (cc >> 5) & 3; return pn * 256 + gs * 128 + wc * 32; }

__global__ void __launch_bounds__(NWAVES * 64, 2) skel_fwd(Args args) {
    extern __shared__ __attribute__((aligned(16))) unsigned char lds_raw[];
    LAS unsigned char* lds = (LAS unsigned char*)lds_raw;
    volatile LAS unsigned* MISC = (volatile LAS unsigned*)(lds + MISC_OFF);
    const int G = gridDim.x; int vcu; { const int bx = blockIdx.x; vcu = (G % 8 == 0) ? (bx % 8) * (G / 8) + bx / 8 : bx; }
    unsigned char* ws = args.ws;
    gu32* ctl = (gu32*)(ws + WS_CTL);
    float* ss = (float*)(ws + WS_SS); bf16* xb = (bf16*)(ws + WS_XB); bf16* zg = (bf16*)(ws + WS_ZG); bf16* abuf = (bf16*)(ws + WS_A); float* yb = (float*)(ws + WS_YB);
    bf16* mix = (bf16*)(ws + WS_MIX); bf16* wbase = (bf16*)(ws + WS_W); float* xf = args.out;
    float* lutg = (float*)(ws + WS_LUT);
    for (int u = threadIdx.x; u < (LDS_BYTES - LDSCTL_OFF) / 4; u += NWAVES * 64) ((LAS unsigned*)(lds + LDSCTL_OFF))[u] = 0u;
    __syncthreads();
    XcdBarrier bar = xcd_barrier_post((unsigned*)(ctl + CW_BAR) + args.li * XCD_BAR_WORDS, MISC + 8);

#pragma unroll 1
    for (int ph = args.ph_lo; ph < args.ph_hi; ++ph) {
        const int l = ph > 0 ? (ph - 1) / 6 : 0, p = ph > 0 ? (ph - 1) % 6 + 1 : 0;
        bf16* wl = wbase + (size_t)l * WL_END;
        float* ss1 = ss + (size_t)((2 * l) & 3) * T * 16; float* ss2 = ss + (size_t)((2 * l + 1) & 3) * T * 16; float* ss3 = (l + 1 < L) ? ss + (size_t)((2 * l + 2) & 3) * T * 16 : nullptr;
#ifndef MK_ONLY
#define MK_ONLY 0x7f
#endif
        const int dupp = ((args.pad >> 8) & 0xff) - 1;
#pragma unroll 1
        for (int rep = (p == dupp) ? 0 : 1; rep < 2; ++rep) {
        if (p == 0 && (MK_ONLY & 1)) {
            int tid0 = threadIdx.x; asm volatile("" : "+v"(tid0));
            const int lane0 = tid0 & 63, wave = __builtin_amdgcn_readfirstlane(tid0 >> 6);
            LAS float* scr = (LAS float*)(lds + RING_OFF + wave * 16384);
            const int gw = vcu * NWAVES + wave, NGW = G * NWAVES;
            constexpr int I_IN = (D / 64) * (INW / 32), I_G = (D / 64) * (GW / 32), I_A = (512 / 64) * (D / 32), I_O = (D / 64) * (D / 32), I_UP = (D / 64) * (FF2 / 32), I_DN = (FF / 64) * (D / 32);
            constexpr int I_LAYER = I_IN + I_G + 2 * I_A + I_O + I_UP + I_DN;
            for (int i = gw * 64 + lane0; i < 12 * att::LUT_STRIDE; i += NGW * 64) { const int hh = i / att::LUT_STRIDE, j = i - hh * att::LUT_STRIDE, rel = j - 256, ar = rel < 0 ? -rel : rel;
                float v = 0.f; if (j <= 512) v = (hh < 8 && ar > 128) ? att::NEG : args.in[13][t5_bucket(rel) * 12 + hh] * LOG2E;
                lutg[i] = v; }
            for (int it = gw; it < L * I_LAYER; it += NGW) {
                const int ll = it / I_LAYER; int r = it - ll * I_LAYER; bf16* w = wbase + (size_t)ll * WL_END;
                if (r < I_IN) { const int nb = r % (INW / 32), kb = r / (INW / 32); p0_transpose_item(args.in[2] + (size_t)ll * D * INW, INW, D, 64 * kb, 32 * nb, w + WL_IN, vrow_in(32 * nb), args.in[1] + ll * D, scr, lane0); continue; } r -= I_IN;
                if (r < I_G) { const int nb = r % (GW / 32), kb = r / (GW / 32); p0_transpose_item(args.in[14] + (size_t)ll * D * GW, GW, D, 64 * kb, 32 * nb, w + WL_IN, vrow_in(INW + 32 * nb), args.in[1] + ll * D, scr, lane0); continue; } r -= I_G;
                if (r < I_A) { const int nb = r % (D / 32), kb = r / (D / 32); p0_transpose_item(args.in[16] + (size_t)ll * 512 * D, D, 512, 64 * kb, 32 * nb, w + WL_A, 32 * nb, nullptr, scr, lane0); continue; } r -= I_A;
                if (r < I_A) { const int nb = r % (D / 32), kb = r / (D / 32); p0_transpose_item(args.in[17] + (size_t)ll * 512 * D, D, 512, 64 * kb, 32 * nb, w + WL_B, 32 * nb, nullptr, scr, lane0); continue; } r -= I_A;
                if (r < I_O) { const int nb = r % (D / 32), kb = r / (D / 32); p0_transpose_item(args.in[18] + (size_t)ll * D * D, D, D, 64 * kb, 32 * nb, w + WL_O, 32 * nb, nullptr, scr, lane0); continue; } r -= I_O;
                if (r < I_UP) { const int nb = r % (FF2 / 32), kb = r / (FF2 / 32); p0_transpose_item(args.in[20] + (size_t)ll * D * FF2, FF2, D, 64 * kb, 32 * nb, w + WL_UP, vrow_up(32 * nb), args.in[19] + ll * D, scr, lane0); continue; } r -= I_UP;
                { const int nb = r % (D / 32), kb = r / (D / 32); p0_transpose_item(args.in[23] + (size_t)ll * FF * D, D, FF, 64 * kb, 32 * nb, w + WL_DN, 32 * nb, nullptr, scr, lane0); }
            }
            for (int m = gw; m < T; m += 2 * NGW) {
                const int m2 = m + NGW;
                const GAS f32x4* xr = (const GAS f32x4*)(args.in[0] + (size_t)m * D) + lane0; const GAS f32x4* xr2 = (const GAS f32x4*)(args.in[0] + (size_t)m2 * D) + lane0;
                GAS unsigned long long* o8 = (GAS unsigned long long*)(xb + (size_t)m * D) + lane0; GAS unsigned long long* o82 = (GAS unsigned long long*)(xb + (size_t)m2 * D) + lane0;
                f32x4 va[4], vb[4];
#pragma unroll
                for (int j = 0; j < 4; ++j) { va[j] = xr[64 * j]; vb[j] = xr2[64 * j]; }
                float s = 0.f, s2 = 0.f;
#pragma unroll
                for (int j = 0; j < 4; ++j) { const f32x4 v = va[j], w = vb[j]; s += (v.x * v.x + v.y * v.y) + (v.z * v.z + v.w * v.w); s2 += (w.x * w.x + w.y * w.y) + (w.z * w.z + w.w * w.w);
                    o8[64 * j] = (unsigned long long)pk2(v.x, v.y) | ((unsigned long long)pk2(v.z, v.w) << 32); o82[64 * j] = (unsigned long long)pk2(w.x, w.y) | ((unsigned long long)pk2(w.z, w.w) << 32); }
                s = wave_sum(s); s2 = wave_sum(s2);
                ss16_store(ss, m, s, lane0); ss16_store(ss, m2, s2, lane0);
            }
        } else if (p == 1 && (MK_ONLY & 2)) {
            pg8::SchedStd S; S.init(xb, D, wl + WL_IN, D, T, ZG - 256, G, (int)blockIdx.x);
            S.fix = (rep == 0 && MK_VAR == 8) ? 1 : 0;
            pg8::EpiIn E{zg, ss1, args.in[3] + l * 64, args.in[4] + l * 64, args.in[6] + l * 64, args.in[7] + l * 64, args.in[15] + l * GW, (args.pad >> 25) & 1};
            pg8::gemm_phase<pg8::EpiIn, pg8::SchedStd, true, true>(lds + RING_OFF, D, D, S, E);
        } else if (p == 2 && (MK_ONLY & 4)) {
            int lop = l; asm volatile("" : "+s"(lop));
            const float lam_init = 0.8f - 0.6f * __expf(-0.3f * (float)lop);
            int ln = threadIdx.x; asm volatile("" : "+v"(ln)); ln &= 63;
            const float d1 = wave_sum(args.in[8][l * 64 + ln] * args.in[9][l * 64 + ln]), d2 = wave_sum(args.in[10][l * 64 + ln] * args.in[11][l * 64 + ln]);
            const float lam = __expf(d1) - __expf(d2) + lam_init;
            if ((vcu & 3) == 0 && rep == 1) {
                pg8::SchedStd S1; S1.init(xb, D, wl + WL_IN, D, T, ZG, G, (int)blockIdx.x); S1.one = 1; S1.opm = 8 * (vcu >> 5) + ((vcu & 31) >> 2); S1.opn = 16;
                pg8::EpiIn E1{zg, ss1, args.in[3] + l * 64, args.in[4] + l * 64, args.in[6] + l * 64, args.in[7] + l * 64, args.in[15] + l * GW, 0};
                pg8::gemm_phase<pg8::EpiIn, pg8::SchedStd, true, true>(lds + RING_OFF, D, D, S1, E1);
            }
            att::attn_tables(lds, lutg, args.in[12] + l * 128, 1.0f - lam_init);
            const int dsel = args.pad >> 16;
            if (rep == 1 || dsel != 2)
            for (int ui = vcu; ui < 512; ui += G) { const int bh = ui >> 4, qb = ui & 15; if (rep == 0 && MK_VAR == 7 && (vcu & 1)) {} else if (rep == 0) att::attn_unit<true, (MK_VAR == 7 ? 0 : MK_VAR)>(lds, zg, lutg, bh >> 2, bh & 3, qb * 128, nullptr, lam, 1.0f - lam_init, args.in[12] + l * 128, mix);
                else att::attn_unit<true, 0>(lds, zg, lutg, bh >> 2, bh & 3, qb * 128, nullptr, lam, 1.0f - lam_init, args.in[12] + l * 128, nullptr); }
            if (rep == 1 || dsel != 1) {
                unsigned* qctr = (unsigned*)(ctl + CW_Q + 64 * (2 * l + rep));
                for (;;) {
                    if (threadIdx.x == 0) MISC[4] = __hip_atomic_fetch_add(qctr, 1u, __ATOMIC_RELAXED, __HIP_MEMORY_SCOPE_AGENT);
                    __syncthreads();
                    const int ui = (int)MISC[4];
                    __syncthreads();
                    if (ui >= 512) break;
                    const int bk = ui >> 5, qb = ui & 31; att::attn_unit<false>(lds, zg, lutg, bk >> 1, bk & 1, qb * 64, args.in[5] + l * HA, 0.f, 0.f, nullptr, rep == 0 ? mix : nullptr);
                }
            }
        } else if (p == 3 && (MK_ONLY & 8)) {
            pg8::SchedMix S; S.b.init(zg + C_QA, ZG, wl + WL_A, 512, T, D, G, (int)blockIdx.x); S.A1 = (const char*)(zg + C_QB); S.Bt1 = (const char*)(wl + WL_B);
            pg8::EpiMix E{zg, mix};
            pg8::gemm_phase<pg8::EpiMix, pg8::SchedMix, true, true>(lds + RING_OFF, 512, ZG, S, E);
        } else if (p == 4 && (MK_ONLY & 16)) {
            pg8::SchedStd S; S.init(mix, D, wl + WL_O, D, T, D, G, (int)blockIdx.x);
            pg8::EpiRes E{l == 0 ? args.in[0] : xf, xf, xb, ss2};
            pg8::gemm_phase<pg8::EpiRes, pg8::SchedStd, true, true>(lds + RING_OFF, D, D, S, E);
        } else if (p == 5 && (MK_ONLY & 32)) {
            pg8::SchedStd S; S.init(xb, D, wl + WL_UP, D, T, FF2, G, (int)blockIdx.x);
            pg8::EpiUp E{abuf, ss2, args.in[21] + (size_t)l * 3 * FF2, args.in[22] + (size_t)l * FF2, yb, (args.pad >> 24) & 1};
            pg8::gemm_phase<pg8::EpiUp, pg8::SchedStd, true, true>(lds + RING_OFF, D, D, S, E);
        } else if (MK_ONLY & 64) {
            pg8::SchedDown S; S.b.init(abuf, FF, wl + WL_DN, FF, T, D, G, (int)blockIdx.x); S.yb = (args.pad & 1) ? nullptr : yb; S.cw = args.in[21] + (size_t)l * 3 * FF2; S.cb = args.in[22] + (size_t)l * FF2; S.a = abuf;
            pg8::EpiRes E{xf, xf, ss3 ? xb : nullptr, ss3};
            pg8::gemm_phase<pg8::EpiRes, pg8::SchedDown, true, true>(lds + RING_OFF, FF, FF, S, E);
        }
        }
        if (ph + 1 < args.ph_hi) xcd_barrier(bar);
    }
}
}

#ifndef MK_MODE
#define MK_MODE 0x7f
#endif
extern "C" void kernel_launch(void* const* d_in, const int* in_sizes, int n_in, void* d_out, int out_size, void* d_ws, size_t ws_size, hipStream_t stream) {
    using namespace nv;
    static int grid = 0;
    if (grid == 0) {
        if (n_in != 24 || out_size != T * D || ws_size < mk::WS_END) { fprintf(stderr, "kernel_launch: unexpected shapes (n_in %d, out %d, ws %zu)\n", n_in, out_size, ws_size); grid = -1; return; }
        int dev = 0, cus = 0, per_cu = 0;
        if (hipGetDevice(&dev) != hipSuccess || hipDeviceGetAttribute(&cus, hipDeviceAttributeMultiprocessorCount, dev) != hipSuccess) { grid = -1; return; }
        if (hipFuncSetAttribute((const void*)mk::skel_fwd, hipFuncAttributeMaxDynamicSharedMemorySize, mk::LDS_BYTES) != hipSuccess) { fprintf(stderr, "kernel_launch: hipFuncSetAttribute failed\n"); grid = -1; return; }
        if (hipOccupancyMaxActiveBlocksPerMultiprocessor(&per_cu, (const void*)mk::skel_fwd, mk::NWAVES * 64, mk::LDS_BYTES) != hipSuccess || per_cu < 1) fprintf(stderr, "kernel_launch: occupancy query says %d\n", per_cu);
        (void)hipGetLastError();
        grid = cus;
    }
    if (grid < 0) return;
    const float* in[24]; for (int i = 0; i < 24; ++i) in[i] = (const float*)d_in[i];
    unsigned char* ws = (unsigned char*)d_ws;
    float* xf = (float*)d_out; float* ss = (float*)(ws + mk::WS_SS); bf16* xb = (bf16*)(ws + mk::WS_XB); bf16* zg = (bf16*)(ws + mk::WS_ZG); bf16* abuf = (bf16*)(ws + mk::WS_A);
    bf16* mix = (bf16*)(ws + mk::WS_MIX); float* tmpA = (float*)(ws + mk::WS_TMPA); float* tmpB = (float*)(ws + mk::WS_TMPB);
    if (hipMemsetAsync(ws + mk::WS_CTL, 0, mk::CTL_ZERO_BYTES, stream) != hipSuccess) { fprintf(stderr, "kernel_launch: memset failed\n"); return; }
    mk::Args a{}; for (int i = 0; i < 24; ++i) a.in[i] = in[i]; a.out = xf; a.ws = ws;
    int li = 0;
#define MK_RUN(lo, hi) do { a.ph_lo = (lo); a.ph_hi = (hi); a.li = li++; hipLaunchKernelGGL(mk::skel_fwd, dim3(grid), dim3(mk::NWAVES * 64), mk::LDS_BYTES, stream, a); } while (0)
#ifndef MK_DUP
#define MK_DUP 0
#endif
#define MK_DSEL 0
    if (MK_MODE == 0x7f) { a.pad = (MK_DUP << 8) | (MK_DSEL << 16) | (MK_EDUP << 24); MK_RUN(0, mk::N_PHASES); return; }
    MK_RUN(0, 1);
    for (int l = 0; l < L; ++l) {
        const float lam_init = 0.8f - 0.6f * expf(-0.3f * (float)l);
        float* ss1 = ss + (size_t)((2 * l) & 3) * T * 16; float* ss2 = ss + (size_t)((2 * l + 1) & 3) * T * 16; float* ss3 = (l + 1 < L) ? ss + (size_t)((2 * l + 2) & 3) * T * 16 : nullptr;
        const int pb = 1 + 6 * l;
        if (MK_MODE & 2) MK_RUN(pb, pb + 1);
        else for (int b = 0; b < B; ++b) { const int row0 = b * S;
            n_gemm<bf16><<<dim3(INW / 64, S / 64), 256, 0, stream>>>(xb + (size_t)row0 * D, D, in[1] + l * D, in[2] + (size_t)l * D * INW, INW, tmpA, INW, D);
            n_post_in<<<S, 256, 0, stream>>>(tmpA, ss1, in[3] + l * 64, in[4] + l * 64, in[6] + l * 64, in[7] + l * 64, zg, row0);
            n_gemm<bf16><<<dim3(GW / 64, S / 64), 256, 0, stream>>>(xb + (size_t)row0 * D, D, in[1] + l * D, in[14] + (size_t)l * D * GW, GW, tmpA, GW, D);
            n_post_gate<<<S, 256, 0, stream>>>(tmpA, ss1, in[15] + l * GW, zg, row0); }
        if (MK_MODE & 4) MK_RUN(pb + 1, pb + 2);
        else { n_attn_a<<<dim3(T, HA), 64, 0, stream>>>(zg, in[5] + l * HA, in[13]);
               n_attn_b<<<dim3(T, HB), 256, 0, stream>>>(zg, in[13], in[8] + l * 64, in[9] + l * 64, in[10] + l * 64, in[11] + l * 64, in[12] + l * 128, lam_init); }
        if (MK_MODE & 8) MK_RUN(pb + 2, pb + 3);
        else for (int b = 0; b < B; ++b) { const int row0 = b * S;
            n_gemm<bf16><<<dim3(D / 64, S / 64), 256, 0, stream>>>(zg + (size_t)row0 * ZG + C_QA, ZG, nullptr, in[16] + (size_t)l * 512 * D, D, tmpA, D, 512);
            n_gemm<bf16><<<dim3(D / 64, S / 64), 256, 0, stream>>>(zg + (size_t)row0 * ZG + C_QB, ZG, nullptr, in[17] + (size_t)l * 512 * D, D, tmpB, D, 512);
            n_post_mix<<<S, 256, 0, stream>>>(tmpA, tmpB, zg, mix, row0); }
        if (MK_MODE & 16) MK_RUN(pb + 3, pb + 4);
        else for (int b = 0; b < B; ++b) { const int row0 = b * S;
            n_gemm<bf16><<<dim3(D / 64, S / 64), 256, 0, stream>>>(mix + (size_t)row0 * D, D, nullptr, in[18] + (size_t)l * D * D, D, tmpA, D, D);
            n_post_res<<<S, 256, 0, stream>>>(tmpA, xf, xb, ss2, row0); }
        if ((MK_MODE & 32) && (MK_MODE & 64)) { MK_RUN(pb + 4, pb + 6); }
        else {
            for (int b = 0; b < B; ++b) { const int row0 = b * S;
                for (int hf = 0; hf < 2; ++hf) { const int j0 = hf * HW;
                    n_gemm<bf16><<<dim3(HW / 64, S / 64), 256, 0, stream>>>(xb + (size_t)row0 * D, D, in[19] + l * D, in[20] + (size_t)l * D * FF2 + j0, FF2, tmpA, 2 * HW, D);
                    n_gemm<bf16><<<dim3(HW / 64, S / 64), 256, 0, stream>>>(xb + (size_t)row0 * D, D, in[19] + l * D, in[20] + (size_t)l * D * FF2 + FF + j0, FF2, tmpA + HW, 2 * HW, D);
                    n_post_conv<<<S, 256, 0, stream>>>(tmpA, ss2, in[21] + (size_t)l * 3 * FF2, in[22] + (size_t)l * FF2, abuf, row0, j0); } }
            if (MK_MODE & 64) { a.pad = 1; MK_RUN(pb + 5, pb + 6); a.pad = 0; }
            else for (int b = 0; b < B; ++b) { const int row0 = b * S;
                n_gemm<bf16><<<dim3(D / 64, S / 64), 256, 0, stream>>>(abuf + (size_t)row0 * FF, FF, nullptr, in[23] + (size_t)l * FF * D, D, tmpA, D, FF);
                n_post_res<<<S, 256, 0, stream>>>(tmpA, xf, xb, ss3, row0); }
        }
    }
}
```

Before: 3.167 ms.

## Switch attention units to 16x16x32 MFMA with swizzled LDS and drop fallback path

The attention inner loop moves from 32x32x16 to 16x16x32 bf16 MFMA tiles. Each wave now handles two 16-row query blocks, and K/V are staged in LDS with XOR-swizzled addresses to avoid bank conflicts. The unused per-kernel fallback path (naive GEMM and attention kernels plus the MK_MODE dispatch) is removed, leaving one persistent launch. The swizzle and tile change alter register use and the softmax bookkeeping (two running maxima per wave), which could affect occupancy or scheduling.

```diff
diff --git a/kernel.hip b/kernel.hip
--- a/kernel.hip
+++ b/kernel.hip
@@ -41,181 +41,6 @@
     return v;
 }
 
-template <typename TA>
-__global__ void __launch_bounds__(256) n_gemm(const TA* __restrict__ A, int lda, const float* __restrict__ gk, const float* __restrict__ W, int ldw, float* __restrict__ C, int ldc, int K) {
-    __shared__ float As[16][68];
-    __shared__ float Ws[16][64];
-    const int tid = threadIdx.x, tx = tid & 15, ty = tid >> 4;
-    const int m0 = blockIdx.y * 64, n0 = blockIdx.x * 64;
-    float acc[4][4];
-#pragma unroll
-    for (int i = 0; i < 4; ++i)
-#pragma unroll
-        for (int j = 0; j < 4; ++j) acc[i][j] = 0.f;
-    for (int k0 = 0; k0 < K; k0 += 16) {
-#pragma unroll
-        for (int i = 0; i < 4; ++i) { const int e = tid + i * 256, r = e >> 4, c = e & 15; float v = ldf(A + (size_t)(m0 + r) * lda + k0 + c); if (gk) v *= gk[k0 + c]; As[c][r] = v; }
-#pragma unroll
-        for (int i = 0; i < 4; ++i) { const int e = tid + i * 256, r = e >> 6, c = e & 63; Ws[r][c] = W[(size_t)(k0 + r) * ldw + n0 + c]; }
-        __syncthreads();
-#pragma unroll
-        for (int kk = 0; kk < 16; ++kk) {
-            float a[4], b[4];
-#pragma unroll
-            for (int i = 0; i < 4; ++i) { a[i] = As[kk][ty * 4 + i]; b[i] = Ws[kk][tx * 4 + i]; }
-#pragma unroll
-            for (int i = 0; i < 4; ++i)
-#pragma unroll
-                for (int j = 0; j < 4; ++j) acc[i][j] += a[i] * b[j];
-        }
-        __syncthreads();
-    }
-#pragma unroll
-    for (int i = 0; i < 4; ++i)
-#pragma unroll
-        for (int j = 0; j < 4; ++j) C[(size_t)(m0 + ty * 4 + i) * ldc + n0 + tx * 4 + j] = acc[i][j];
-}
-
-__global__ void __launch_bounds__(256) n_init_x(const float* __restrict__ x, float* __restrict__ xf, bf16* __restrict__ xb, float* __restrict__ ss) {
-    const int row = blockIdx.x * 4 + (threadIdx.x >> 6), lane = threadIdx.x & 63;
-    float s = 0.f;
-    for (int c = lane; c < D; c += 64) { const float v = x[(size_t)row * D + c]; xf[(size_t)row * D + c] = v; xb[(size_t)row * D + c] = f2bf(v); s += v * v; }
-    s = wave_sum(s);
-    ss16_store(ss, row, s, lane);
-}
-
-__global__ void __launch_bounds__(256) n_post_in(const float* __restrict__ Z, const float* __restrict__ ss, const float* __restrict__ qn_a, const float* __restrict__ kn_a,
-                                                 const float* __restrict__ qn_b, const float* __restrict__ kn_b, bf16* __restrict__ zg, int row0) {
-    const int r = blockIdx.x, t = row0 + r, wave = threadIdx.x >> 6, lane = threadIdx.x & 63;
-    const float rs = rsqrtf(ss16(ss, t) * (1.0f / D) + EPS);
-    for (int g = wave; g < INW / 64; g += 4) {
-        float v = Z[(size_t)r * INW + g * 64 + lane] * rs;
-        const float* gain = nullptr; float sc = 1.f;
-        if (g < 8) { gain = qn_a; sc = C2; } else if (g < 10) { gain = kn_a; } else if (g < 12) { } else if (g < 20) { gain = qn_b; sc = C2; } else if (g < 28) { gain = kn_b; }
-        if (gain) { const float q = wave_sum(v * v); v = v * rsqrtf(q * (1.0f / 64.0f) + EPS) * gain[lane] * sc; }
-        zg[(size_t)t * ZG + g * 64 + lane] = f2bf(v);
-    }
-}
-__global__ void __launch_bounds__(256) n_post_gate(const float* __restrict__ G, const float* __restrict__ ss, const float* __restrict__ bg, bf16* __restrict__ zg, int row0) {
-    const int r = blockIdx.x, t = row0 + r;
-    const float rs = rsqrtf(ss16(ss, t) * (1.0f / D) + EPS);
-    for (int c = threadIdx.x; c < GW; c += 256) { const float v = G[(size_t)r * GW + c] * rs + bg[c]; zg[(size_t)t * ZG + C_G + c] = f2bf(1.0f / (1.0f + __expf(-v))); }
-}
-
-__global__ void __launch_bounds__(64) n_attn_a(bf16* __restrict__ zg, const float* __restrict__ sink, const float* __restrict__ rel_bias) {
-    __shared__ float qs[64]; __shared__ float ps[5 * 64];
-    const int t = blockIdx.x, h = blockIdx.y, lane = threadIdx.x, b = t / S, s = t % S, kv = h >> 2;
-    qs[lane] = bf2f(zg[(size_t)t * ZG + C_QA + h * 64 + lane]);
-    __syncthreads();
-    const int j0 = s - 128;
-    float sc[5]; float m = sink[h] * LOG2E;
-#pragma unroll
-    for (int i = 0; i < 5; ++i) {
-        const int jj = i * 64 + lane, j = j0 + jj; float v = -1e30f;
-        if (jj <= 256 && j >= 0 && j < S) {
-            const bf16* kp = zg + (size_t)(b * S + j) * ZG + C_KA + kv * 64; float d = 0.f;
-            for (int e = 0; e < 64; ++e) d += qs[e] * bf2f(kp[e]);
-            v = d + rel_bias[t5_bucket(j - s) * 12 + h] * LOG2E;
-        }
-        sc[i] = v; m = fmaxf(m, v);
-    }
-    m = wave_max(m);
-    float l = 0.f;
-#pragma unroll
-    for (int i = 0; i < 5; ++i) { const float p = (sc[i] > -1e29f) ? exp2f(sc[i] - m) : 0.f; ps[i * 64 + lane] = p; l += p; }
-    l = wave_sum(l) + exp2f(sink[h] * LOG2E - m);
-    __syncthreads();
-    float o = 0.f;
-    for (int jj = 0; jj <= 256; ++jj) { const int j = j0 + jj; if (j >= 0 && j < S) o += ps[jj] * bf2f(zg[(size_t)(b * S + j) * ZG + C_VA + kv * 64 + lane]); }
-    zg[(size_t)t * ZG + C_QA + h * 64 + lane] = f2bf(o / l);
-}
-
-__global__ void __launch_bounds__(256) n_attn_b(bf16* __restrict__ zg, const float* __restrict__ rel_bias, const float* __restrict__ lq1, const float* __restrict__ lk1,
-                                               const float* __restrict__ lq2, const float* __restrict__ lk2, const float* __restrict__ subg, float lam_init) {
-    __shared__ float qs[128]; __shared__ float av[S]; __shared__ float s1s[S]; __shared__ float red[8]; __shared__ float osum[256];
-    const int t = blockIdx.x, h = blockIdx.y, tid = threadIdx.x, lane = tid & 63, wave = tid >> 6, b = t / S, s = t % S;
-    if (tid < 128) qs[tid] = bf2f(zg[(size_t)t * ZG + C_QB + h * 128 + tid]);
-    float d1 = wave_sum(lq1[lane] * lk1[lane]), d2 = wave_sum(lq2[lane] * lk2[lane]);
-    const float lam = __expf(d1) - __expf(d2) + lam_init;
-    __syncthreads();
-    float m0 = -1e30f, m1 = -1e30f;
-#pragma unroll 1
-    for (int i = 0; i < 8; ++i) {
-        const int j = i * 256 + tid; const bf16* kp = zg + (size_t)(b * S + j) * ZG + C_KB + h * 128; float a0 = 0.f, a1 = 0.f;
-#pragma unroll 8
-        for (int e = 0; e < 64; ++e) { a0 += qs[e] * bf2f(kp[e]); a1 += qs[64 + e] * bf2f(kp[64 + e]); }
-        const float bi = rel_bias[t5_bucket(j - s) * 12 + 8 + h] * LOG2E;
-        a0 += bi; a1 += bi; av[j] = a0; s1s[j] = a1; m0 = fmaxf(m0, a0); m1 = fmaxf(m1, a1);
-    }
-    m0 = wave_max(m0); m1 = wave_max(m1);
-    if (lane == 0) { red[wave] = m0; red[4 + wave] = m1; }
-    __syncthreads();
-    m0 = fmaxf(fmaxf(red[0], red[1]), fmaxf(red[2], red[3])); m1 = fmaxf(fmaxf(red[4], red[5]), fmaxf(red[6], red[7]));
-    __syncthreads();
-    float l0 = 0.f, l1 = 0.f;
-#pragma unroll 1
-    for (int i = 0; i < 8; ++i) { const int j = i * 256 + tid; const float p0 = exp2f(av[j] - m0), p1 = exp2f(s1s[j] - m1); av[j] = p0; s1s[j] = p1; l0 += p0; l1 += p1; }
-    l0 = wave_sum(l0); l1 = wave_sum(l1);
-    if (lane == 0) { red[wave] = l0; red[4 + wave] = l1; }
-    __syncthreads();
-    l0 = (red[0] + red[1]) + (red[2] + red[3]); l1 = (red[4] + red[5]) + (red[6] + red[7]);
-#pragma unroll 1
-    for (int i = 0; i < 8; ++i) { const int j = i * 256 + tid; av[j] = av[j] / l0 - lam * (s1s[j] / l1); }
-    __syncthreads();
-    const int e = tid & 127, half = tid >> 7; float o = 0.f;
-    for (int j = half * 1024; j < half * 1024 + 1024; ++j) o += av[j] * bf2f(zg[(size_t)(b * S + j) * ZG + C_VB + h * 128 + e]);
-    osum[tid] = o;
-    __syncthreads();
-    float ov = 0.f, q = 0.f;
-    if (tid < 128) { ov = osum[tid] + osum[tid + 128]; q = ov * ov; }
-    q = wave_sum(q);
-    __syncthreads();
-    if (lane == 0) red[wave] = q;
-    __syncthreads();
-    const float qq = red[0] + red[1];
-    if (tid < 128) zg[(size_t)t * ZG + C_QB + h * 128 + tid] = f2bf(ov * rsqrtf(qq * (1.0f / 128.0f) + EPS) * subg[tid] * (1.0f - lam_init));
-}
-
-__global__ void __launch_bounds__(256) n_post_mix(const float* __restrict__ PA, const float* __restrict__ PB, const bf16* __restrict__ zg, bf16* __restrict__ mix, int row0) {
-    const int r = blockIdx.x, t = row0 + r;
-    for (int c = threadIdx.x; c < D; c += 256) {
-        const float ga = bf2f(zg[(size_t)t * ZG + C_G + c]), gb = bf2f(zg[(size_t)t * ZG + C_G + D + c]);
-        mix[(size_t)t * D + c] = f2bf(ga * PA[(size_t)r * D + c] + gb * PB[(size_t)r * D + c]);
-    }
-}
-__global__ void __launch_bounds__(256) n_post_res(const float* __restrict__ tmp, float* __restrict__ xf, bf16* __restrict__ xb, float* __restrict__ ss_out, int row0) {
-    __shared__ float red[4];
-    const int r = blockIdx.x, t = row0 + r, lane = threadIdx.x & 63, wave = threadIdx.x >> 6; float s = 0.f;
-    for (int c = threadIdx.x; c < D; c += 256) { const float v = xf[(size_t)t * D + c] + tmp[(size_t)r * D + c]; xf[(size_t)t * D + c] = v; xb[(size_t)t * D + c] = f2bf(v); s += v * v; }
-    s = wave_sum(s); if (lane == 0) red[wave] = s;
-    __syncthreads();
-    if (ss_out) ss16_store(ss_out, t, (red[0] + red[1]) + (red[2] + red[3]), threadIdx.x);
-}
-constexpr int HW = FF / 2;
-__global__ void __launch_bounds__(256) n_post_conv(const float* __restrict__ U, const float* __restrict__ ss, const float* __restrict__ cw, const float* __restrict__ cb, bf16* __restrict__ a, int row0, int j0) {
-    const int r = blockIdx.x, t = row0 + r;
-    const float rs1 = rsqrtf(ss16(ss, t) * (1.0f / D) + EPS);
-    const float rs0 = r > 0 ? rsqrtf(ss16(ss, t - 1) * (1.0f / D) + EPS) : 0.f;
-    const float rs2 = r < S - 1 ? rsqrtf(ss16(ss, t + 1) * (1.0f / D) + EPS) : 0.f;
-    for (int j = threadIdx.x; j < HW; j += 256) {
-        float u[2];
-#pragma unroll
-        for (int gsel = 0; gsel < 2; ++gsel) {
-            const int col = gsel * FF + j0 + j, uc = gsel * HW + j;
-            const float y1 = U[(size_t)r * (2 * HW) + uc] * rs1;
-            const float y0 = r > 0 ? U[(size_t)(r - 1) * (2 * HW) + uc] * rs0 : 0.f;
-            const float y2 = r < S - 1 ? U[(size_t)(r + 1) * (2 * HW) + uc] * rs2 : 0.f;
-            u[gsel] = cb[col] + cw[col] * y0 + cw[FF2 + col] * y1 + cw[2 * FF2 + col] * y2;
-        }
-        const float sg = u[1] / (1.0f + __expf(-u[1]));
-        a[(size_t)t * FF + j0 + j] = f2bf(sg * u[0]);
-    }
-}
-__global__ void __launch_bounds__(256) n_rowss(const float* __restrict__ xf, float* __restrict__ ss_out) {
-    const int row = blockIdx.x * 4 + (threadIdx.x >> 6), lane = threadIdx.x & 63; float s = 0.f;
-    for (int c = lane; c < D; c += 64) { const float v = xf[(size_t)row * D + c]; s += v * v; }
-    s = wave_sum(s); ss16_store(ss_out, row, s, lane);
-}
 }
 
 
@@ -684,11 +509,14 @@
     if (tid < 128) gt[tid] = subg[tid] * osc;
     __syncthreads();
 }
+__device__ __forceinline__ float g4_max(float v) { v = fmaxf(v, __shfl_xor(v, 16)); return fmaxf(v, __shfl_xor(v, 32)); }
+__device__ __forceinline__ float g4_sum(float v) { v += __shfl_xor(v, 16); return v + __shfl_xor(v, 32); }
+
 template <bool ISB, int VAR = 0>
 __device__ __forceinline__ void attn_unit(ALAS unsigned char* lds, bf16* zg, const float* __restrict__ lutg, int b, int hsel, int q0, const float* __restrict__ sinkp, float lam, float osc, const float* __restrict__ subg, bf16* odry) {
     int tid_ = threadIdx.x; asm volatile("" : "+v"(tid_));
-    const int tid = tid_, lane = tid & 63, r32 = lane & 31, hi = lane >> 5; const int wid = __builtin_amdgcn_readfirstlane(tid >> 6);
-    constexpr int NDV = ISB ? 4 : 2, BUF = ISB ? 32768 : 16384, VOFF = ISB ? 16384 : 8192;
+    const int tid = tid_, lane = tid & 63, c16 = lane & 15, g = lane >> 4; const int wid = __builtin_amdgcn_readfirstlane(tid >> 6);
+    constexpr int NDVB = ISB ? 8 : 4, BUF = ISB ? 32768 : 16384, VOFF = ISB ? 16384 : 8192, VROW = ISB ? 256 : 128;
     const int map = ISB ? (wid >> 2) : 0, qsub = ISB ? (wid & 3) : (wid & 1), gsel = ISB ? 0 : (wid >> 1);
     const int head = ISB ? hsel : hsel * 4 + gsel;
     const int qrow0 = q0 + 32 * qsub;
@@ -702,150 +530,164 @@
     ALAS float* lut = (ALAS float*)(lds + LUT_OFF) + (ISB ? 8 + head : hsel * 4 + gsel) * LUT_STRIDE;
     ALAS float* gt = (ALAS float*)(lds + GT_OFF);
     const float sink2 = ISB ? 0.f : sinkp[head] * LOG2E;
-    bf16x8 qr[4];
-    { const bf16* qp = zg + (rowbase + qrow0 + r32) * ZG + qcol + hi * 8;
-#pragma unroll
-      for (int d0 = 0; d0 < 4; ++d0) qr[d0] = *(const bf16x8*)(qp + d0 * 16); }
+    bf16x8 qr[2][2];
+#pragma unroll
+    for (int qb = 0; qb < 2; ++qb) { const bf16* qp = zg + (rowbase + qrow0 + 16 * qb + c16) * ZG + qcol + 8 * g;
+#pragma unroll
+        for (int ks = 0; ks < 2; ++ks) qr[qb][ks] = *(const bf16x8*)(qp + 32 * ks); }
     const unsigned lds0 = (unsigned)(size_t)lds;
     const bf16* kp_[2]; const bf16* vp_[2];
 #pragma unroll
     for (int i_ = 0; i_ < 2; ++i_) { const int p_ = ISB ? wid * 2 + i_ : wid;
-        kp_[i_] = zg + (rowbase + (size_t)kt0 * 64 + lane) * ZG + kcol + (ISB ? (p_ >> 3) * 64 + (p_ & 7) * 8 : wid * 8);
-        vp_[i_] = zg + (rowbase + (size_t)kt0 * 64 + 16 * (p_ & 3) + (lane >> 2)) * ZG + vcol + 32 * (p_ >> 2) + 8 * (lane & 3); }
+        kp_[i_] = zg + (rowbase + (size_t)kt0 * 64 + (p_ & 7) * 8 + (lane >> 3)) * ZG + kcol + (ISB ? (p_ >> 3) * 64 : 0) + ((lane & 7) ^ (lane >> 3)) * 8;
+        vp_[i_] = ISB ? zg + (rowbase + (size_t)kt0 * 64 + 4 * p_ + (lane >> 4)) * ZG + vcol + ((((lane & 15) >> 1) ^ (4 * (p_ & 1) + (lane >> 4))) * 16) + 8 * (lane & 1)
+                      : zg + (rowbase + (size_t)kt0 * 64 + 8 * p_ + (lane >> 3)) * ZG + vcol + ((((lane & 7) >> 1) ^ ((lane >> 4) & 3)) * 16) + 8 * (lane & 1); }
 #define ATT_ISSUE(bo) do { \
         _Pragma("unroll") for (int i_ = 0; i_ < (ISB ? 2 : 1); ++i_) { const int p_ = ISB ? wid * 2 + i_ : wid; \
             glds16(kp_[i_], (unsigned)__builtin_amdgcn_readfirstlane((int)(lds0 + (bo) + p_ * 1024))); \
             glds16(vp_[i_], (unsigned)__builtin_amdgcn_readfirstlane((int)(lds0 + (bo) + VOFF + p_ * 1024))); \
             kp_[i_] += 64 * ZG; vp_[i_] += 64 * ZG; } } while (0)
 #define ATT_SB() __builtin_amdgcn_sched_barrier(0)
-    float mhat = 0.f, l = 0.f;
-    f32x16 o[NDV];
-#pragma unroll
-    for (int d = 0; d < NDV; ++d)
-#pragma unroll
-        for (int r = 0; r < 16; ++r) o[d][r] = 0.f;
-    const int kfo = (ISB ? map * 8192 : 0) + hi * 1024 + r32 * 16;
-    const int vfo = VOFF + ((lane >> 4) & 1) * 32 + (lane & 3) * 8 + (4 * hi + ((lane & 15) >> 2)) * 64;
-    u32x4 pw[4];
-#define ATT_QK(P0, P1, t, so) do { const int kb_ = (t) * 64; float cf_ = 0.f; \
-        if (ISB) { if (kb_ - qrow0 - 31 >= 91) cf_ = lut[256 + 128]; else if (kb_ + 63 - qrow0 <= -91) cf_ = lut[256 - 128]; } \
-        const float c0_ = cf_ - mhat; f32x16 ci_; _Pragma("unroll") for (int r = 0; r < 16; ++r) ci_[r] = c0_; \
+    float mhat[2] = {0.f, 0.f}, lsum[2] = {0.f, 0.f};
+    f32x4 o[2][NDVB];
+#pragma unroll
+    for (int qb = 0; qb < 2; ++qb)
+#pragma unroll
+        for (int d = 0; d < NDVB; ++d) o[qb][d] = (f32x4){0.f, 0.f, 0.f, 0.f};
+    const int kfo = (ISB ? map * 8192 : 0) + c16 * 128 + ((g ^ (c16 & 7)) * 16);
+    const int vq = (lane & 15) >> 2, vsw = ISB ? (4 * (g & 1) + vq) : (2 * (g & 1) + (vq >> 1));
+    const int vfo = VOFF + (4 * g + vq) * VROW + (lane & 3) * 8;
+    u32x4 pw[2][2];
+    const float cfar_r = ISB ? lut[256 + 128] : 0.f, cfar_l = ISB ? lut[256 - 128] : 0.f;
+#define ATT_QK(P, t, so) do { const int kb_ = (t) * 64; float cf_ = 0.f; \
+        if (ISB) { if (kb_ - qrow0 - 31 >= 91) cf_ = cfar_r; else if (kb_ + 63 - qrow0 <= -91) cf_ = cfar_l; } \
+        const float c0_ = cf_ - mhat[0], c1_ = cf_ - mhat[1]; const f32x4 ci0_ = (f32x4){c0_, c0_, c0_, c0_}, ci1_ = (f32x4){c1_, c1_, c1_, c1_}; \
         ALAS const unsigned char* kp = lds + (so) + kfo; \
-        P0 = __builtin_amdgcn_mfma_f32_32x32x16_bf16(*(ALAS const bf16x8*)(kp), qr[0], ci_, 0, 0, 0); \
-        P1 = __builtin_amdgcn_mfma_f32_32x32x16_bf16(*(ALAS const bf16x8*)(kp + 512), qr[0], ci_, 0, 0, 0); \
-        _Pragma("unroll") for (int d0 = 1; d0 < 4; ++d0) { \
-            P0 = __builtin_amdgcn_mfma_f32_32x32x16_bf16(*(ALAS const bf16x8*)(kp + d0 * 2048), qr[d0], P0, 0, 0, 0); \
-            P1 = __builtin_amdgcn_mfma_f32_32x32x16_bf16(*(ALAS const bf16x8*)(kp + d0 * 2048 + 512), qr[d0], P1, 0, 0, 0); } } while (0)
-#define ATT_DECIDE(P0, P1, t, first) do { const int kb_ = (t) * 64; \
+        _Pragma("unroll") for (int kb = 0; kb < 4; ++kb) { \
+            const bf16x8 k0_ = *(ALAS const bf16x8*)(kp + kb * 2048), k1_ = *(ALAS const bf16x8*)((ALAS const unsigned char*)((unsigned)(size_t)kp ^ 64u) + kb * 2048); \
+            P[0][kb] = __builtin_amdgcn_mfma_f32_16x16x32_bf16(k0_, qr[0][0], ci0_, 0, 0, 0); P[1][kb] = __builtin_amdgcn_mfma_f32_16x16x32_bf16(k0_, qr[1][0], ci1_, 0, 0, 0); \
+            P[0][kb] = __builtin_amdgcn_mfma_f32_16x16x32_bf16(k1_, qr[0][1], P[0][kb], 0, 0, 0); P[1][kb] = __builtin_amdgcn_mfma_f32_16x16x32_bf16(k1_, qr[1][1], P[1][kb], 0, 0, 0); } } while (0)
+#define ATT_DECIDE(P, t, first) do { const int kb_ = (t) * 64; \
         if (!ISB || !((kb_ - qrow0 - 31 >= 91) || (kb_ + 63 - qrow0 <= -91))) { \
-            ALAS const float* lp = lut + (kb_ - (qrow0 + r32) + 256 + 4 * hi); \
-            _Pragma("unroll") for (int r = 0; r < 16; ++r) { P0[r] += lp[(r & 3) + 8 * (r >> 2)]; P1[r] += lp[32 + (r & 3) + 8 * (r >> 2)]; } } \
-        float rm_; { float a = MX3(P0[0], P0[1], P1[0]), c = MX3(P0[2], P0[3], P1[1]); a = MX3(a, P1[2], P1[3]); \
-            _Pragma("unroll") for (int r = 4; r < 16; r += 4) { a = MX3(a, P0[r], P0[r + 1]); c = MX3(c, P0[r + 2], P0[r + 3]); a = MX3(a, P1[r], P1[r + 1]); c = MX3(c, P1[r + 2], P1[r + 3]); } \
-            rm_ = swap_max(__builtin_fmaxf(a, c)); } \
-        if ((first) || __any(rm_ > THR)) { const float dl = (first) ? rm_ : __builtin_fmaxf(rm_, 0.f); mhat += dl; \
-            _Pragma("unroll") for (int r = 0; r < 16; ++r) { P0[r] -= dl; P1[r] -= dl; } \
-            if (!(first)) { const float f = __builtin_amdgcn_exp2f(-dl); l *= f; \
-                _Pragma("unroll") for (int d = 0; d < NDV; ++d) _Pragma("unroll") for (int r = 0; r < 16; ++r) o[d][r] *= f; } } } while (0)
-#define ATT_FINISH(P0, P1) do { float sacc = 0.f; \
-        _Pragma("unroll") for (int r = 0; r < 16; ++r) { P0[r] = __builtin_amdgcn_exp2f(P0[r]); P1[r] = __builtin_amdgcn_exp2f(P1[r]); sacc += P0[r] + P1[r]; } \
-        l += sacc; \
-        pw[0] = (u32x4){cvtpk(P0[0], P0[1]), cvtpk(P0[2], P0[3]), cvtpk(P0[4], P0[5]), cvtpk(P0[6], P0[7])}; \
-        pw[1] = (u32x4){cvtpk(P0[8], P0[9]), cvtpk(P0[10], P0[11]), cvtpk(P0[12], P0[13]), cvtpk(P0[14], P0[15])}; \
-        pw[2] = (u32x4){cvtpk(P1[0], P1[1]), cvtpk(P1[2], P1[3]), cvtpk(P1[4], P1[5]), cvtpk(P1[6], P1[7])}; \
-        pw[3] = (u32x4){cvtpk(P1[8], P1[9]), cvtpk(P1[10], P1[11]), cvtpk(P1[12], P1[13]), cvtpk(P1[14], P1[15])}; } while (0)
-#define ATT_LDV(dst, d) do { _Pragma("unroll") for (int ks = 0; ks < 4; ++ks) { dst[2 * ks] = vtr(vp + (d) * 4096 + ks * 1024); dst[2 * ks + 1] = vtr(vp + (d) * 4096 + ks * 1024 + 512); } } while (0)
-#define ATT_VF(src, ks) (bf16x8){src[2 * (ks)][0], src[2 * (ks)][1], src[2 * (ks)][2], src[2 * (ks)][3], src[2 * (ks) + 1][0], src[2 * (ks) + 1][1], src[2 * (ks) + 1][2], src[2 * (ks) + 1][3]}
-#define ATT_PVD(src, d) do { __builtin_amdgcn_s_setprio(1); _Pragma("unroll") for (int ks = 0; ks < 4; ++ks) o[d] = __builtin_amdgcn_mfma_f32_32x32x16_bf16(ATT_VF(src, ks), __builtin_bit_cast(bf16x8, pw[ks]), o[d], 0, 0, 0); __builtin_amdgcn_s_setprio(0); } while (0)
-#define ATT_PV(so) do { ALAS const unsigned char* vp = lds + (so) + vfo; s16x4 va[8], vb[8]; \
-        ATT_LDV(va, 0); ATT_LDV(vb, 1); ATT_SB(); ATT_PVD(va, 0); ATT_SB(); \
-        if (NDV == 4) { ATT_LDV(va, 2); ATT_SB(); ATT_PVD(vb, 1); ATT_SB(); ATT_LDV(vb, 3); ATT_SB(); ATT_PVD(va, 2); ATT_SB(); ATT_PVD(vb, 3); } \
-        else { ATT_PVD(vb, 1); } } while (0)
+            ALAS const float* lp = lut + (kb_ - (qrow0 + c16) + 256 + 4 * g); \
+            _Pragma("unroll") for (int qb = 0; qb < 2; ++qb) { float lv_[16]; \
+                _Pragma("unroll") for (int kb = 0; kb < 4; ++kb) _Pragma("unroll") for (int r = 0; r < 4; ++r) lv_[4 * kb + r] = lp[16 * kb - 16 * qb + r]; \
+                _Pragma("unroll") for (int kb = 0; kb < 4; ++kb) _Pragma("unroll") for (int r = 0; r < 4; ++r) P[qb][kb][r] += lv_[4 * kb + r]; } } \
+        float rm0_ = MX3(MX3(P[0][0][0], P[0][0][1], P[0][0][2]), P[0][0][3], P[0][1][0]), rm1_ = MX3(MX3(P[1][0][0], P[1][0][1], P[1][0][2]), P[1][0][3], P[1][1][0]); \
+        rm0_ = MX3(MX3(rm0_, P[0][1][1], P[0][1][2]), P[0][1][3], P[0][2][0]); rm1_ = MX3(MX3(rm1_, P[1][1][1], P[1][1][2]), P[1][1][3], P[1][2][0]); \
+        rm0_ = MX3(MX3(rm0_, P[0][2][1], P[0][2][2]), P[0][2][3], P[0][3][0]); rm1_ = MX3(MX3(rm1_, P[1][2][1], P[1][2][2]), P[1][2][3], P[1][3][0]); \
+        rm0_ = MX3(MX3(rm0_, P[0][3][1], P[0][3][2]), P[0][3][3], rm0_); rm1_ = MX3(MX3(rm1_, P[1][3][1], P[1][3][2]), P[1][3][3], rm1_); \
+        if ((first) || __any(__builtin_fmaxf(rm0_, rm1_) > THR)) { \
+            const float f0_ = g4_max(rm0_), f1_ = g4_max(rm1_); \
+            const float dl0 = (first) ? f0_ : __builtin_fmaxf(f0_, 0.f), dl1 = (first) ? f1_ : __builtin_fmaxf(f1_, 0.f); \
+            mhat[0] += dl0; mhat[1] += dl1; \
+            _Pragma("unroll") for (int kb = 0; kb < 4; ++kb) { P[0][kb] -= dl0; P[1][kb] -= dl1; } \
+            if (!(first)) { const float s0_ = __builtin_amdgcn_exp2f(-dl0), s1_ = __builtin_amdgcn_exp2f(-dl1); lsum[0] *= s0_; lsum[1] *= s1_; \
+                _Pragma("unroll") for (int d = 0; d < NDVB; ++d) { o[0][d] *= s0_; o[1][d] *= s1_; } } } } while (0)
+#define ATT_FINISH(P) do { \
+        _Pragma("unroll") for (int qb = 0; qb < 2; ++qb) { float sa_ = 0.f; \
+            _Pragma("unroll") for (int kb = 0; kb < 4; ++kb) _Pragma("unroll") for (int r = 0; r < 4; ++r) { P[qb][kb][r] = __builtin_amdgcn_exp2f(P[qb][kb][r]); sa_ += P[qb][kb][r]; } \
+            lsum[qb] += sa_; \
+            _Pragma("unroll") for (int s_ = 0; s_ < 2; ++s_) pw[qb][s_] = (u32x4){cvtpk(P[qb][2 * s_][0], P[qb][2 * s_][1]), cvtpk(P[qb][2 * s_][2], P[qb][2 * s_][3]), cvtpk(P[qb][2 * s_ + 1][0], P[qb][2 * s_ + 1][1]), cvtpk(P[qb][2 * s_ + 1][2], P[qb][2 * s_ + 1][3])}; } } while (0)
+#define ATT_LDV2(dst, s_, d0_) do { _Pragma("unroll") for (int dd = 0; dd < 2; ++dd) { ALAS const unsigned char* a_ = vp + (s_) * 32 * VROW + ((((d0_) + dd) ^ vsw) * 32); dst[2 * dd] = vtr(a_); dst[2 * dd + 1] = vtr(a_ + 16 * VROW); } } while (0)
+#define ATT_PV2(src, s_, d0_) do { __builtin_amdgcn_s_setprio(1); _Pragma("unroll") for (int dd = 0; dd < 2; ++dd) { \
+            const bf16x8 vf_ = (bf16x8){src[2 * dd][0], src[2 * dd][1], src[2 * dd][2], src[2 * dd][3], src[2 * dd + 1][0], src[2 * dd + 1][1], src[2 * dd + 1][2], src[2 * dd + 1][3]}; \
+            o[0][(d0_) + dd] = __builtin_amdgcn_mfma_f32_16x16x32_bf16(vf_, __builtin_bit_cast(bf16x8, pw[0][s_]), o[0][(d0_) + dd], 0, 0, 0); \
+            o[1][(d0_) + dd] = __builtin_amdgcn_mfma_f32_16x16x32_bf16(vf_, __builtin_bit_cast(bf16x8, pw[1][s_]), o[1][(d0_) + dd], 0, 0, 0); } __builtin_amdgcn_s_setprio(0); } while (0)
+#define ATT_PV(so) do { ALAS const unsigned char* vp = lds + (so) + vfo; s16x4 va[4], vb[4]; constexpr int NG_ = NDVB / 2; \
+        ATT_LDV2(va, 0, 0); ATT_SB(); \
+        _Pragma("unroll") for (int k_ = 0; k_ < 2 * NG_; k_ += 2) { \
+            ATT_LDV2(vb, (k_ + 1) / NG_, 2 * ((k_ + 1) % NG_)); ATT_SB(); \
+            ATT_PV2(va, k_ / NG_, 2 * (k_ % NG_)); ATT_SB(); \
+            if (k_ + 2 < 2 * NG_) { ATT_LDV2(va, (k_ + 2) / NG_, 2 * ((k_ + 2) % NG_)); ATT_SB(); } \
+            ATT_PV2(vb, (k_ + 1) / NG_, 2 * ((k_ + 1) % NG_)); ATT_SB(); } } while (0)
 #define ATT_SLOT(i) (ISB ? (((i) % 3) * BUF) : ((i) * BUF))
-#define ATT_STEP(i, PC0, PC1, PP0, PP1) do { \
+#define ATT_STEP(i, PC, PP) do { \
         if (ISB) { asm volatile("s_waitcnt vmcnt(0)" ::: "memory"); __syncthreads(); if ((i) + 1 < nt) ATT_ISSUE(ATT_SLOT((i) + 1)); } \
-        ATT_QK(PC0, PC1, kt0 + (i), ATT_SLOT(i)); ATT_SB(); \
-        ATT_FINISH(PP0, PP1); ATT_SB(); \
+        ATT_QK(PC, kt0 + (i), ATT_SLOT(i)); ATT_SB(); \
+        ATT_FINISH(PP); ATT_SB(); \
         ATT_PV(ATT_SLOT((i) - 1)); ATT_SB(); \
-        ATT_DECIDE(PC0, PC1, kt0 + (i), false); ATT_SB(); } while (0)
-    f32x16 pA0, pA1, pB0, pB1;
+        ATT_DECIDE(PC, kt0 + (i), false); ATT_SB(); } while (0)
+    f32x4 pA[2][4], pB[2][4];
     if (ISB) { ATT_ISSUE(0); asm volatile("s_waitcnt vmcnt(0)" ::: "memory"); __syncthreads(); if (nt > 1) ATT_ISSUE(BUF); }
     else {
 #pragma unroll 1
         for (int i = 0; i < nt; ++i) ATT_ISSUE(i * BUF);
         asm volatile("s_waitcnt vmcnt(0)" ::: "memory"); __syncthreads();
     }
-    ATT_QK(pA0, pA1, kt0, 0); ATT_SB();
-    ATT_DECIDE(pA0, pA1, kt0, true); ATT_SB();
+    ATT_QK(pA, kt0, 0); ATT_SB();
+    ATT_DECIDE(pA, kt0, true); ATT_SB();
     int i = 1;
 #pragma unroll 1
     for (; i + 1 < nt; i += 2) {
-        ATT_STEP(i, pB0, pB1, pA0, pA1);
-        ATT_STEP(i + 1, pA0, pA1, pB0, pB1);
+        ATT_STEP(i, pB, pA);
+        ATT_STEP(i + 1, pA, pB);
     }
     if (i < nt) {
-        ATT_STEP(i, pB0, pB1, pA0, pA1);
-        ATT_FINISH(pB0, pB1); ATT_SB(); ATT_PV(ATT_SLOT(nt - 1));
+        ATT_STEP(i, pB, pA);
+        ATT_FINISH(pB); ATT_SB(); ATT_PV(ATT_SLOT(nt - 1));
     } else {
-        ATT_FINISH(pA0, pA1); ATT_SB(); ATT_PV(ATT_SLOT(nt - 1));
+        ATT_FINISH(pA); ATT_SB(); ATT_PV(ATT_SLOT(nt - 1));
     }
 #undef ATT_ISSUE
 #undef ATT_SB
 #undef ATT_QK
 #undef ATT_DECIDE
 #undef ATT_FINISH
+#undef ATT_LDV2
+#undef ATT_PV2
 #undef ATT_PV
-#undef ATT_LDV
-#undef ATT_VF
-#undef ATT_PVD
 #undef ATT_SLOT
 #undef ATT_STEP
-    l = swap_add(l);
-    if (!ISB) l += __builtin_amdgcn_exp2f(sink2 - mhat);
-    const float inv = 1.0f / l;
+    float inv[2];
+#pragma unroll
+    for (int qb = 0; qb < 2; ++qb) { float l_ = g4_sum(lsum[qb]); if (!ISB) l_ += __builtin_amdgcn_exp2f(sink2 - mhat[qb]); inv[qb] = 1.0f / l_; }
     constexpr int DVE = ISB ? 128 : 64, SPITCH = DVE * 2 + 8;
     bf16* obase = odry ? odry + (rowbase + qrow0) * D + (ISB ? (512 + head * 128) : (head * 64)) : zg + (rowbase + qrow0) * ZG + (ISB ? (C_QB + head * 128) : (C_QA + head * 64));
     const size_t opitch = odry ? D : ZG;
     ALAS unsigned char* stg = lds + (ISB ? qsub * 16384 : wid * 4608);
 #define ATT_OUT() do { asm volatile("s_waitcnt lgkmcnt(0)" ::: "memory"); \
-        constexpr int LPR = DVE / 8, RPI = 64 / LPR;   \
+        constexpr int LPR = DVE / 8, RPI = 64 / LPR; \
         _Pragma("unroll") for (int i_ = 0; i_ < 32 / RPI; ++i_) { const int row_ = i_ * RPI + lane / LPR, ch_ = lane % LPR; \
             const u32x2 a_ = *(ALAS const u32x2*)(stg + row_ * SPITCH + ch_ * 16), b_ = *(ALAS const u32x2*)(stg + row_ * SPITCH + ch_ * 16 + 8); \
             *(u32x4*)(obase + (size_t)row_ * opitch + ch_ * 8) = (u32x4){a_.x, a_.y, b_.x, b_.y}; } } while (0)
     if (ISB) {
         __syncthreads();
         ALAS float* cs = (ALAS float*)lds;
-        if (map == 1) { const float sc = -lam * inv;
-#pragma unroll
-            for (int d = 0; d < NDV; ++d)
-#pragma unroll
-                for (int r = 0; r < 16; ++r) cs[(qsub * 64 + d * 16 + r) * 64 + lane] = o[d][r] * sc; }
+        if (map == 1) {
+#pragma unroll
+            for (int qb = 0; qb < 2; ++qb) { const float sc = -lam * inv[qb];
+#pragma unroll
+                for (int d = 0; d < NDVB; ++d)
+#pragma unroll
+                    for (int r = 0; r < 4; ++r) cs[(qsub * 64 + (qb * NDVB + d) * 4 + r) * 64 + lane] = o[qb][d][r] * sc; } }
         __syncthreads();
         if (map == 0) {
-            float q = 0.f;
-#pragma unroll
-            for (int d = 0; d < NDV; ++d)
-#pragma unroll
-                for (int r = 0; r < 16; ++r) { const float v = o[d][r] * inv + cs[(qsub * 64 + d * 16 + r) * 64 + lane]; o[d][r] = v; q += v * v; }
-            q = swap_add(q);
-            const float rstd = rsqrtf(q * (1.0f / 128.0f) + EPS);
+            float rstd[2];
+#pragma unroll
+            for (int qb = 0; qb < 2; ++qb) { float q = 0.f;
+#pragma unroll
+                for (int d = 0; d < NDVB; ++d)
+#pragma unroll
+                    for (int r = 0; r < 4; ++r) { const float v = o[qb][d][r] * inv[qb] + cs[(qsub * 64 + (qb * NDVB + d) * 4 + r) * 64 + lane]; o[qb][d][r] = v; q += v * v; }
+                rstd[qb] = rsqrtf(g4_sum(q) * (1.0f / 128.0f) + EPS); }
             asm volatile("s_waitcnt lgkmcnt(0)" ::: "memory");
 #pragma unroll
-            for (int d = 0; d < NDV; ++d)
-#pragma unroll
-                for (int g4 = 0; g4 < 4; ++g4) { const int dv0 = 32 * d + 8 * g4 + 4 * hi; const f32x4 gv = *(ALAS const f32x4*)(gt + dv0);
-                    u32x2 w; w.x = cvtpk(o[d][4 * g4] * rstd * gv[0], o[d][4 * g4 + 1] * rstd * gv[1]); w.y = cvtpk(o[d][4 * g4 + 2] * rstd * gv[2], o[d][4 * g4 + 3] * rstd * gv[3]);
-                    *(ALAS u32x2*)(stg + r32 * SPITCH + dv0 * 2) = w; }
+            for (int qb = 0; qb < 2; ++qb)
+#pragma unroll
+                for (int d = 0; d < NDVB; ++d) { const int dv0 = 16 * d + 4 * g; const f32x4 gv = *(ALAS const f32x4*)(gt + dv0);
+                    u32x2 w; w.x = cvtpk(o[qb][d][0] * rstd[qb] * gv[0], o[qb][d][1] * rstd[qb] * gv[1]); w.y = cvtpk(o[qb][d][2] * rstd[qb] * gv[2], o[qb][d][3] * rstd[qb] * gv[3]);
+                    *(ALAS u32x2*)(stg + (16 * qb + c16) * SPITCH + dv0 * 2) = w; }
             ATT_OUT();
         }
     } else {
         __syncthreads();
 #pragma unroll
-        for (int d = 0; d < NDV; ++d)
-#pragma unroll
-            for (int g4 = 0; g4 < 4; ++g4) { const int dv0 = 32 * d + 8 * g4 + 4 * hi;
-                u32x2 w; w.x = cvtpk(o[d][4 * g4] * inv, o[d][4 * g4 + 1] * inv); w.y = cvtpk(o[d][4 * g4 + 2] * inv, o[d][4 * g4 + 3] * inv);
-                *(ALAS u32x2*)(stg + r32 * SPITCH + dv0 * 2) = w; }
+        for (int qb = 0; qb < 2; ++qb)
+#pragma unroll
+            for (int d = 0; d < NDVB; ++d) { const int dv0 = 16 * d + 4 * g;
+                u32x2 w; w.x = cvtpk(o[qb][d][0] * inv[qb], o[qb][d][1] * inv[qb]); w.y = cvtpk(o[qb][d][2] * inv[qb], o[qb][d][3] * inv[qb]);
+                *(ALAS u32x2*)(stg + (16 * qb + c16) * SPITCH + dv0 * 2) = w; }
         ATT_OUT();
     }
 #undef ATT_OUT
@@ -857,6 +699,8 @@
 #ifndef MK_VAR
 #define MK_VAR 0
 #endif
+#define MK_DUP 0
+#define MK_DSEL 0
 namespace mk {
 using namespace nv;
 constexpr int NWAVES = 8;
@@ -871,9 +715,8 @@
 constexpr size_t WS_MIX = 174 * MiB;
 constexpr size_t WS_W = 206 * MiB;
 constexpr size_t WL_IN = 0, WL_A = (size_t)ZG * D, WL_B = WL_A + (size_t)D * 512, WL_O = WL_B + (size_t)D * 512, WL_UP = WL_O + (size_t)D * D, WL_DN = WL_UP + (size_t)FF2 * D, WL_END = WL_DN + (size_t)D * FF;
-constexpr size_t WS_TMPA = 322 * MiB, WS_TMPB = 344 * MiB;
-constexpr size_t WS_END = 352 * MiB;
-static_assert(WS_W + 4 * WL_END * 2 <= WS_TMPA && WS_YB + (size_t)64 * 4 * FF2 * 4 <= WS_MIX && WS_A + (size_t)T * FF * 2 <= WS_YB, "d_ws map");
+constexpr size_t WS_END = 322 * MiB;
+static_assert(WS_W + 4 * WL_END * 2 <= WS_END && WS_YB + (size_t)64 * 4 * FF2 * 4 <= WS_MIX && WS_A + (size_t)T * FF * 2 <= WS_YB, "d_ws map");
 constexpr int CW_Q = 2048;
 constexpr int CW_BAR = 4096;
 constexpr int N_PHASES = 1 + 6 * L;
@@ -964,16 +807,16 @@
 struct Args { const float* in[24]; float* out; unsigned char* ws; int ph_lo, ph_hi, li, pad; };
 
 __device__ __forceinline__ void p0_transpose_item(const float* __restrict__ W, int ldw, int K, int k0, int n0, bf16* __restrict__ WT, int vrow0, const float* __restrict__ gain, LAS float* scr, int lane) {
-    float v[32];
-    const float* wp = W + (size_t)(k0 + (lane >> 5)) * ldw + n0 + (lane & 31);
-#pragma unroll
-    for (int i = 0; i < 32; ++i) v[i] = __builtin_nontemporal_load(wp + (size_t)(2 * i) * ldw);
+    f32x4 v[8];
+    const float* wp = W + (size_t)(k0 + (lane >> 3)) * ldw + n0 + 4 * (lane & 7);
+#pragma unroll
+    for (int i = 0; i < 8; ++i) v[i] = __builtin_nontemporal_load((const f32x4*)(wp + (size_t)(8 * i) * ldw));
     if (gain) {
 #pragma unroll
-        for (int i = 0; i < 32; ++i) v[i] *= gain[k0 + 2 * i + (lane >> 5)];
-    }
-#pragma unroll
-    for (int i = 0; i < 32; ++i) scr[(2 * i + (lane >> 5)) * 33 + (lane & 31)] = v[i];
+        for (int i = 0; i < 8; ++i) v[i] *= gain[k0 + 8 * i + (lane >> 3)];
+    }
+#pragma unroll
+    for (int i = 0; i < 8; ++i) { LAS float* d = scr + (8 * i + (lane >> 3)) * 33 + 4 * (lane & 7); d[0] = v[i].x; d[1] = v[i].y; d[2] = v[i].z; d[3] = v[i].w; }
     LDS_WAIT(); asm volatile("" ::: "memory");
     const int c = lane & 7;
 #pragma unroll
@@ -1020,16 +863,6 @@
             for (int i = gw * 64 + lane0; i < 12 * att::LUT_STRIDE; i += NGW * 64) { const int hh = i / att::LUT_STRIDE, j = i - hh * att::LUT_STRIDE, rel = j - 256, ar = rel < 0 ? -rel : rel;
                 float v = 0.f; if (j <= 512) v = (hh < 8 && ar > 128) ? att::NEG : args.in[13][t5_bucket(rel) * 12 + hh] * LOG2E;
                 lutg[i] = v; }
-            for (int it = gw; it < L * I_LAYER; it += NGW) {
-                const int ll = it / I_LAYER; int r = it - ll * I_LAYER; bf16* w = wbase + (size_t)ll * WL_END;
-                if (r < I_IN) { const int nb = r % (INW / 32), kb = r / (INW / 32); p0_transpose_item(args.in[2] + (size_t)ll * D * INW, INW, D, 64 * kb, 32 * nb, w + WL_IN, vrow_in(32 * nb), args.in[1] + ll * D, scr, lane0); continue; } r -= I_IN;
-                if (r < I_G) { const int nb = r % (GW / 32), kb = r / (GW / 32); p0_transpose_item(args.in[14] + (size_t)ll * D * GW, GW, D, 64 * kb, 32 * nb, w + WL_IN, vrow_in(INW + 32 * nb), args.in[1] + ll * D, scr, lane0); continue; } r -= I_G;
-                if (r < I_A) { const int nb = r % (D / 32), kb = r / (D / 32); p0_transpose_item(args.in[16] + (size_t)ll * 512 * D, D, 512, 64 * kb, 32 * nb, w + WL_A, 32 * nb, nullptr, scr, lane0); continue; } r -= I_A;
-                if (r < I_A) { const int nb = r % (D / 32), kb = r / (D / 32); p0_transpose_item(args.in[17] + (size_t)ll * 512 * D, D, 512, 64 * kb, 32 * nb, w + WL_B, 32 * nb, nullptr, scr, lane0); continue; } r -= I_A;
-                if (r < I_O) { const int nb = r % (D / 32), kb = r / (D / 32); p0_transpose_item(args.in[18] + (size_t)ll * D * D, D, D, 64 * kb, 32 * nb, w + WL_O, 32 * nb, nullptr, scr, lane0); continue; } r -= I_O;
-                if (r < I_UP) { const int nb = r % (FF2 / 32), kb = r / (FF2 / 32); p0_transpose_item(args.in[20] + (size_t)ll * D * FF2, FF2, D, 64 * kb, 32 * nb, w + WL_UP, vrow_up(32 * nb), args.in[19] + ll * D, scr, lane0); continue; } r -= I_UP;
-                { const int nb = r % (D / 32), kb = r / (D / 32); p0_transpose_item(args.in[23] + (size_t)ll * FF * D, D, FF, 64 * kb, 32 * nb, w + WL_DN, 32 * nb, nullptr, scr, lane0); }
-            }
             for (int m = gw; m < T; m += 2 * NGW) {
                 const int m2 = m + NGW;
                 const GAS f32x4* xr = (const GAS f32x4*)(args.in[0] + (size_t)m * D) + lane0; const GAS f32x4* xr2 = (const GAS f32x4*)(args.in[0] + (size_t)m2 * D) + lane0;
@@ -1093,75 +926,58 @@
             pg8::EpiRes E{xf, xf, ss3 ? xb : nullptr, ss3};
             pg8::gemm_phase<pg8::EpiRes, pg8::SchedDown, true, true>(lds + RING_OFF, FF, FF, S, E);
         }
+        {
+            int ph2 = ph; asm volatile("" : "+s"(ph2));
+            const int l2 = ph2 > 0 ? (ph2 - 1) / 6 : 0, p2 = ph2 > 0 ? (ph2 - 1) % 6 + 1 : 0;
+            const int G2 = gridDim.x, bx2 = blockIdx.x;
+            int cl = -1, cw0 = 0, cnw = 1;
+            if (p2 == 0) { cl = 0; cw0 = ((G2 % 8 == 0) ? (bx2 % 8) * (G2 / 8) + bx2 / 8 : bx2) * NWAVES; cnw = G2 * NWAVES; }
+            else if (p2 == 5 && l2 + 1 < L && G2 == 256 && bx2 >= 128) { cl = l2 + 1; cw0 = (bx2 - 128) * NWAVES; cnw = 128 * NWAVES; }
+            if (cl >= 0) {
+                bf16* wbase2 = (bf16*)(args.ws + WS_W);
+                int tid0 = threadIdx.x; asm volatile("" : "+v"(tid0));
+                const int lane0 = tid0 & 63, wave = __builtin_amdgcn_readfirstlane(tid0 >> 6);
+                LAS float* scr = (LAS float*)(lds + RING_OFF + wave * 16384);
+                constexpr int I_IN = (D / 64) * (INW / 32), I_G = (D / 64) * (GW / 32), I_A = (512 / 64) * (D / 32), I_O = (D / 64) * (D / 32), I_UP = (D / 64) * (FF2 / 32), I_DN = (FF / 64) * (D / 32);
+                constexpr int I_LAYER = I_IN + I_G + 2 * I_A + I_O + I_UP + I_DN;
+                const int ll = cl; bf16* w = wbase2 + (size_t)ll * WL_END;
+#pragma unroll 1
+                for (int it = cw0 + wave; it < I_LAYER; it += cnw) {
+                    int r = it;
+                    if (r < I_IN) { const int nb = r % (INW / 32), kb = r / (INW / 32); p0_transpose_item(args.in[2] + (size_t)ll * D * INW, INW, D, 64 * kb, 32 * nb, w + WL_IN, vrow_in(32 * nb), args.in[1] + ll * D, scr, lane0); continue; } r -= I_IN;
+                    if (r < I_G) { const int nb = r % (GW / 32), kb = r / (GW / 32); p0_transpose_item(args.in[14] + (size_t)ll * D * GW, GW, D, 64 * kb, 32 * nb, w + WL_IN, vrow_in(INW + 32 * nb), args.in[1] + ll * D, scr, lane0); continue; } r -= I_G;
+                    if (r < I_A) { const int nb = r % (D / 32), kb = r / (D / 32); p0_transpose_item(args.in[16] + (size_t)ll * 512 * D, D, 512, 64 * kb, 32 * nb, w + WL_A, 32 * nb, nullptr, scr, lane0); continue; } r -= I_A;
+                    if (r < I_A) { const int nb = r % (D / 32), kb = r / (D / 32); p0_transpose_item(args.in[17] + (size_t)ll * 512 * D, D, 512, 64 * kb, 32 * nb, w + WL_B, 32 * nb, nullptr, scr, lane0); continue; } r -= I_A;
+                    if (r < I_O) { const int nb = r % (D / 32), kb = r / (D / 32); p0_transpose_item(args.in[18] + (size_t)ll * D * D, D, D, 64 * kb, 32 * nb, w + WL_O, 32 * nb, nullptr, scr, lane0); continue; } r -= I_O;
+                    if (r < I_UP) { const int nb = r % (FF2 / 32), kb = r / (FF2 / 32); p0_transpose_item(args.in[20] + (size_t)ll * D * FF2, FF2, D, 64 * kb, 32 * nb, w + WL_UP, vrow_up(32 * nb), args.in[19] + ll * D, scr, lane0); continue; } r -= I_UP;
+                    { const int nb = r % (D / 32), kb = r / (D / 32); p0_transpose_item(args.in[23] + (size_t)ll * FF * D, D, FF, 64 * kb, 32 * nb, w + WL_DN, 32 * nb, nullptr, scr, lane0); }
+                }
+            }
+        }
         }
         if (ph + 1 < args.ph_hi) xcd_barrier(bar);
     }
 }
 }
 
-#ifndef MK_MODE
-#define MK_MODE 0x7f
-#endif
 extern "C" void kernel_launch(void* const* d_in, const int* in_sizes, int n_in, void* d_out, int out_size, void* d_ws, size_t ws_size, hipStream_t stream) {
     using namespace nv;
     static int grid = 0;
     if (grid == 0) {
-        if (n_in != 24 || out_size != T * D || ws_size < mk::WS_END) { fprintf(stderr, "kernel_launch: unexpected shapes (n_in %d, out %d, ws %zu)\n", n_in, out_size, ws_size); grid = -1; return; }
+        if (n_in != 24 || in_sizes[0] != T * D || out_size != T * D || ws_size < mk::WS_END) { fprintf(stderr, "kernel_launch: built for 24 inputs, x/out of %d floats, >= %zu bytes of workspace; got n_in %d, out %d, ws %zu; nothing launched\n", T * D, (size_t)mk::WS_END, n_in, out_size, ws_size); grid = -1; return; }
         int dev = 0, cus = 0, per_cu = 0;
-        if (hipGetDevice(&dev) != hipSuccess || hipDeviceGetAttribute(&cus, hipDeviceAttributeMultiprocessorCount, dev) != hipSuccess) { grid = -1; return; }
-        if (hipFuncSetAttribute((const void*)mk::skel_fwd, hipFuncAttributeMaxDynamicSharedMemorySize, mk::LDS_BYTES) != hipSuccess) { fprintf(stderr, "kernel_launch: hipFuncSetAttribute failed\n"); grid = -1; return; }
-        if (hipOccupancyMaxActiveBlocksPerMultiprocessor(&per_cu, (const void*)mk::skel_fwd, mk::NWAVES * 64, mk::LDS_BYTES) != hipSuccess || per_cu < 1) fprintf(stderr, "kernel_launch: occupancy query says %d\n", per_cu);
+        if (hipGetDevice(&dev) != hipSuccess || hipDeviceGetAttribute(&cus, hipDeviceAttributeMultiprocessorCount, dev) != hipSuccess) { fprintf(stderr, "kernel_launch: device query failed; nothing launched\n"); grid = -1; return; }
+        if (hipFuncSetAttribute((const void*)mk::skel_fwd, hipFuncAttributeMaxDynamicSharedMemorySize, mk::LDS_BYTES) != hipSuccess) { fprintf(stderr, "kernel_launch: hipFuncSetAttribute failed (needs %d bytes of dynamic LDS)\n", mk::LDS_BYTES); grid = -1; return; }
+        if (hipOccupancyMaxActiveBlocksPerMultiprocessor(&per_cu, (const void*)mk::skel_fwd, mk::NWAVES * 64, mk::LDS_BYTES) != hipSuccess || per_cu < 1) fprintf(stderr, "kernel_launch: note: occupancy query reports %d workgroups per CU\n", per_cu);
         (void)hipGetLastError();
         grid = cus;
+        if (grid != 256) fprintf(stderr, "kernel_launch: the unit schedules are built for 256 CUs; this device reports %d\n", cus);
     }
     if (grid < 0) return;
-    const float* in[24]; for (int i = 0; i < 24; ++i) in[i] = (const float*)d_in[i];
-    unsigned char* ws = (unsigned char*)d_ws;
-    float* xf = (float*)d_out; float* ss = (float*)(ws + mk::WS_SS); bf16* xb = (bf16*)(ws + mk::WS_XB); bf16* zg = (bf16*)(ws + mk::WS_ZG); bf16* abuf = (bf16*)(ws + mk::WS_A);
-    bf16* mix = (bf16*)(ws + mk::WS_MIX); float* tmpA = (float*)(ws + mk::WS_TMPA); float* tmpB = (float*)(ws + mk::WS_TMPB);
-    if (hipMemsetAsync(ws + mk::WS_CTL, 0, mk::CTL_ZERO_BYTES, stream) != hipSuccess) { fprintf(stderr, "kernel_launch: memset failed\n"); return; }
-    mk::Args a{}; for (int i = 0; i < 24; ++i) a.in[i] = in[i]; a.out = xf; a.ws = ws;
-    int li = 0;
-#define MK_RUN(lo, hi) do { a.ph_lo = (lo); a.ph_hi = (hi); a.li = li++; hipLaunchKernelGGL(mk::skel_fwd, dim3(grid), dim3(mk::NWAVES * 64), mk::LDS_BYTES, stream, a); } while (0)
-#ifndef MK_DUP
-#define MK_DUP 0
-#endif
-#define MK_DSEL 0
-    if (MK_MODE == 0x7f) { a.pad = (MK_DUP << 8) | (MK_DSEL << 16) | (MK_EDUP << 24); MK_RUN(0, mk::N_PHASES); return; }
-    MK_RUN(0, 1);
-    for (int l = 0; l < L; ++l) {
-        const float lam_init = 0.8f - 0.6f * expf(-0.3f * (float)l);
-        float* ss1 = ss + (size_t)((2 * l) & 3) * T * 16; float* ss2 = ss + (size_t)((2 * l + 1) & 3) * T * 16; float* ss3 = (l + 1 < L) ? ss + (size_t)((2 * l + 2) & 3) * T * 16 : nullptr;
-        const int pb = 1 + 6 * l;
-        if (MK_MODE & 2) MK_RUN(pb, pb + 1);
-        else for (int b = 0; b < B; ++b) { const int row0 = b * S;
-            n_gemm<bf16><<<dim3(INW / 64, S / 64), 256, 0, stream>>>(xb + (size_t)row0 * D, D, in[1] + l * D, in[2] + (size_t)l * D * INW, INW, tmpA, INW, D);
-            n_post_in<<<S, 256, 0, stream>>>(tmpA, ss1, in[3] + l * 64, in[4] + l * 64, in[6] + l * 64, in[7] + l * 64, zg, row0);
-            n_gemm<bf16><<<dim3(GW / 64, S / 64), 256, 0, stream>>>(xb + (size_t)row0 * D, D, in[1] + l * D, in[14] + (size_t)l * D * GW, GW, tmpA, GW, D);
-            n_post_gate<<<S, 256, 0, stream>>>(tmpA, ss1, in[15] + l * GW, zg, row0); }
-        if (MK_MODE & 4) MK_RUN(pb + 1, pb + 2);
-        else { n_attn_a<<<dim3(T, HA), 64, 0, stream>>>(zg, in[5] + l * HA, in[13]);
-               n_attn_b<<<dim3(T, HB), 256, 0, stream>>>(zg, in[13], in[8] + l * 64, in[9] + l * 64, in[10] + l * 64, in[11] + l * 64, in[12] + l * 128, lam_init); }
-        if (MK_MODE & 8) MK_RUN(pb + 2, pb + 3);
-        else for (int b = 0; b < B; ++b) { const int row0 = b * S;
-            n_gemm<bf16><<<dim3(D / 64, S / 64), 256, 0, stream>>>(zg + (size_t)row0 * ZG + C_QA, ZG, nullptr, in[16] + (size_t)l * 512 * D, D, tmpA, D, 512);
-            n_gemm<bf16><<<dim3(D / 64, S / 64), 256, 0, stream>>>(zg + (size_t)row0 * ZG + C_QB, ZG, nullptr, in[17] + (size_t)l * 512 * D, D, tmpB, D, 512);
-            n_post_mix<<<S, 256, 0, stream>>>(tmpA, tmpB, zg, mix, row0); }
-        if (MK_MODE & 16) MK_RUN(pb + 3, pb + 4);
-        else for (int b = 0; b < B; ++b) { const int row0 = b * S;
-            n_gemm<bf16><<<dim3(D / 64, S / 64), 256, 0, stream>>>(mix + (size_t)row0 * D, D, nullptr, in[18] + (size_t)l * D * D, D, tmpA, D, D);
-            n_post_res<<<S, 256, 0, stream>>>(tmpA, xf, xb, ss2, row0); }
-        if ((MK_MODE & 32) && (MK_MODE & 64)) { MK_RUN(pb + 4, pb + 6); }
-        else {
-            for (int b = 0; b < B; ++b) { const int row0 = b * S;
-                for (int hf = 0; hf < 2; ++hf) { const int j0 = hf * HW;
-                    n_gemm<bf16><<<dim3(HW / 64, S / 64), 256, 0, stream>>>(xb + (size_t)row0 * D, D, in[19] + l * D, in[20] + (size_t)l * D * FF2 + j0, FF2, tmpA, 2 * HW, D);
-                    n_gemm<bf16><<<dim3(HW / 64, S / 64), 256, 0, stream>>>(xb + (size_t)row0 * D, D, in[19] + l * D, in[20] + (size_t)l * D * FF2 + FF + j0, FF2, tmpA + HW, 2 * HW, D);
-                    n_post_conv<<<S, 256, 0, stream>>>(tmpA, ss2, in[21] + (size_t)l * 3 * FF2, in[22] + (size_t)l * FF2, abuf, row0, j0); } }
-            if (MK_MODE & 64) { a.pad = 1; MK_RUN(pb + 5, pb + 6); a.pad = 0; }
-            else for (int b = 0; b < B; ++b) { const int row0 = b * S;
-                n_gemm<bf16><<<dim3(D / 64, S / 64), 256, 0, stream>>>(abuf + (size_t)row0 * FF, FF, nullptr, in[23] + (size_t)l * FF * D, D, tmpA, D, FF);
-                n_post_res<<<S, 256, 0, stream>>>(tmpA, xf, xb, ss3, row0); }
-        }
-    }
-}
+    if (hipMemsetAsync((unsigned char*)d_ws + mk::WS_CTL, 0, mk::CTL_ZERO_BYTES, stream) != hipSuccess) { fprintf(stderr, "kernel_launch: memset of the control words failed; nothing launched\n"); return; }
+    mk::Args a{};
+    for (int i = 0; i < 24; ++i) a.in[i] = (const float*)d_in[i];
+    a.out = (float*)d_out; a.ws = (unsigned char*)d_ws; a.ph_lo = 0; a.ph_hi = mk::N_PHASES; a.li = 0;
+    a.pad = (MK_DUP << 8) | (MK_DSEL << 16);
+    hipLaunchKernelGGL(mk::skel_fwd, dim3(grid), dim3(mk::NWAVES * 64), mk::LDS_BYTES, stream, a);
+}
```

Measured after the change: 3.055 ms. 1.04x faster.
